# Optimization experiments

Measured on AMD Instinct MI355X. Metric: run time of the kernel, lower is better.

The kernel has to match this reference:

```python
import numpy as np
import jax
import jax.numpy as jnp
from jax import lax


D_MODEL = 1024
BATCH = 8
SEQ = 2048
DEPTH = 2

N_MIXERS = 4
GROUP_WIDTH = D_MODEL // N_MIXERS
D_MIX = N_MIXERS * GROUP_WIDTH
CONV_WIDTH = 31
POOL_WINDOWS = (2, 4, 8, 16)
POOL_GROUP = GROUP_WIDTH // len(POOL_WINDOWS)
SGU_HEADS = 4
SGU_HEAD_DIM = GROUP_WIDTH // SGU_HEADS
SGU_CHUNK = 128
ATT_HEADS = 4
HEAD_DIM = GROUP_WIDTH // ATT_HEADS
KV_DIM = HEAD_DIM
ROPE_DIM = HEAD_DIM // 4
ROPE_THETA = 500000.0
CMP_BLOCK = 32
CMP_STRIDE = 16
SLC_BLOCK = 64
N_SELECT = 8
N_LOCAL = 2
WINDOW = 512
Q_BLOCK = 128
N_BRANCH = 3
D_FF = 4 * D_MODEL
NORM_EPS = 1e-6
NEG_INF = -1e30
FORCE_SCORE = 1e9
IN_WIDTHS = (GROUP_WIDTH, GROUP_WIDTH, GROUP_WIDTH, GROUP_WIDTH, GROUP_WIDTH, ATT_HEADS * HEAD_DIM, KV_DIM, KV_DIM, KV_DIM, KV_DIM, KV_DIM, KV_DIM, ATT_HEADS * N_BRANCH)
D_IN = 5 * GROUP_WIDTH + ATT_HEADS * HEAD_DIM + 6 * KV_DIM + ATT_HEADS * N_BRANCH


def rms_norm(x, g):
    xf = x.astype(jnp.float32)
    y = xf * lax.rsqrt(jnp.mean(xf * xf, axis=-1, keepdims=True) + NORM_EPS)
    return (y * g.astype(jnp.float32)).astype(x.dtype)


def layer_norm(x, g, b):
    xf = x.astype(jnp.float32)
    mu = jnp.mean(xf, axis=-1, keepdims=True)
    var = jnp.mean(jnp.square(xf - mu), axis=-1, keepdims=True)
    y = (xf - mu) * lax.rsqrt(var + NORM_EPS)
    return (y * g.astype(jnp.float32) + b.astype(jnp.float32)).astype(x.dtype)


def rope(x, pos):
    half = ROPE_DIM // 2
    inv = ROPE_THETA ** (-jnp.arange(half, dtype=jnp.float32) * 2.0 / ROPE_DIM)
    ang = pos.astype(jnp.float32)[..., None] * inv
    cos = jnp.cos(ang)[:, :, None, :]
    sin = jnp.sin(ang)[:, :, None, :]
    xf = x.astype(jnp.float32)
    x1 = xf[..., :half]
    x2 = xf[..., half:ROPE_DIM]
    out = jnp.concatenate([x1 * cos - x2 * sin, x2 * cos + x1 * sin, xf[..., ROPE_DIM:]], axis=-1)
    return out.astype(x.dtype)


def conv_group(a, gate, w, b, ln_g, ln_b):
    h = a * jax.nn.sigmoid(gate)
    c = h.shape[-1]
    h = lax.conv_general_dilated(h, w[:, None, :], window_strides=(1,), padding=[(CONV_WIDTH - 1, 0)], dimension_numbers=('NWC', 'WIO', 'NWC'), feature_group_count=c) + b
    return jax.nn.silu(layer_norm(h, ln_g, ln_b))


def pool_group(p, w, scale):
    bsz, s, c = p.shape
    cs = jnp.pad(jnp.cumsum(p.astype(jnp.float32), axis=1), ((0, 0), (1, 0), (0, 0)))
    t = jnp.arange(s)
    outs = []
    for gi, win in enumerate(POOL_WINDOWS):
        sl = slice(gi * POOL_GROUP, (gi + 1) * POOL_GROUP)
        lo = jnp.maximum(t + 1 - win, 0)
        total = cs[:, 1:, sl] - cs[:, lo, sl]
        count = (t + 1 - lo).astype(jnp.float32)[None, :, None]
        mixed = (total / count - p[..., sl].astype(jnp.float32)).astype(p.dtype)
        outs.append(jnp.einsum('bsc,cd->bsd', mixed, w[gi]))
    return jnp.concatenate(outs, axis=-1) * scale


def sgu_group(u, v, ln_g, ln_b, w_s, b_s):
    bsz, s, c = u.shape
    u = jax.nn.gelu(u)
    v = layer_norm(jax.nn.gelu(v), ln_g, ln_b)
    nc = s // SGU_CHUNK
    v = v.reshape(bsz, nc, SGU_CHUNK, SGU_HEADS, SGU_HEAD_DIM)
    mask = jnp.tril(jnp.ones((SGU_CHUNK, SGU_CHUNK), dtype=bool))
    w = jnp.where(mask[None], w_s, 0)
    mixed = jnp.einsum('hts,bcshd->bcthd', w, v) + jnp.transpose(b_s)[None, None, :, :, None]
    return u * mixed.reshape(bsz, s, c)


def nsa_group(q, kc, vc, ks, vs, kw, vw, gates, positions, pe_k, w1_k, w2_k, pe_v, w1_v, w2_v):
    bsz, s, _ = q.shape
    scale = HEAD_DIM ** -0.5
    t = jnp.arange(s)
    q = rope(q.reshape(bsz, s, ATT_HEADS, HEAD_DIM), positions)

    n_cmp = (s - CMP_BLOCK) // CMP_STRIDE + 1
    blk_start = jnp.arange(n_cmp) * CMP_STRIDE
    blk_end = blk_start + CMP_BLOCK - 1
    blk_idx = blk_start[:, None] + jnp.arange(CMP_BLOCK)[None, :]

    def compress(xx, pe, w1, w2):
        xb = xx[:, blk_idx] + pe
        hid = jax.nn.gelu(jnp.einsum('bnf,fd->bnd', xb.reshape(bsz, n_cmp, CMP_BLOCK * KV_DIM), w1))
        return jnp.einsum('bnd,de->bne', hid, w2)

    k_cmp = compress(kc, pe_k, w1_k, w2_k)
    v_cmp = compress(vc, pe_v, w1_v, w2_v)
    k_cmp = rope(k_cmp[:, :, None], positions[:, blk_end])[:, :, 0]
    s_cmp = jnp.einsum('bthd,bnd->bhtn', q, k_cmp).astype(jnp.float32) * scale
    cmp_mask = blk_end[None, :] <= t[:, None]
    p_cmp = jax.nn.softmax(jnp.where(cmp_mask, s_cmp, NEG_INF), axis=-1) * cmp_mask
    o_cmp = jnp.einsum('bhtn,bnd->bthd', p_cmp.astype(v_cmp.dtype), v_cmp)

    n_slc = s // SLC_BLOCK
    k_sel = min(N_SELECT, n_slc)
    slc_start = jnp.arange(n_slc) * SLC_BLOCK
    overlap = jnp.clip(jnp.minimum(blk_start[:, None] + CMP_BLOCK, slc_start[None, :] + SLC_BLOCK) - jnp.maximum(blk_start[:, None], slc_start[None, :]), 0).astype(jnp.float32) / CMP_STRIDE
    imp = jnp.einsum('bhtn,nj->btj', p_cmp, overlap)
    q_blk = t // SLC_BLOCK
    j = jnp.arange(n_slc)
    back = q_blk[:, None] - j[None, :]
    forced = (j[None, :] == 0) | ((back >= 0) & (back < N_LOCAL))
    imp = jnp.where(forced, FORCE_SCORE, jnp.where(back < 0, -1.0, imp))
    _, sel = lax.top_k(imp, k_sel)

    k_blocks = rope(ks[:, :, None], positions)[:, :, 0].reshape(bsz, n_slc, SLC_BLOCK, KV_DIM)
    v_blocks = vs.reshape(bsz, n_slc, SLC_BLOCK, KV_DIM)
    nq = s // Q_BLOCK

    def slc_chunk(args):
        qc, sc, tc = args
        kg = jax.vmap(lambda kb, ix: kb[ix])(k_blocks, sc)
        vg = jax.vmap(lambda vb, ix: vb[ix])(v_blocks, sc)
        sco = jnp.einsum('bqhd,bqkld->bhqkl', qc, kg).astype(jnp.float32) * scale
        kpos = sc[..., None] * SLC_BLOCK + jnp.arange(SLC_BLOCK)
        mask = (kpos <= tc[None, :, None, None])[:, None]
        sco = jnp.where(mask, sco, NEG_INF).reshape(bsz, ATT_HEADS, Q_BLOCK, k_sel * SLC_BLOCK)
        p = jax.nn.softmax(sco, axis=-1).reshape(bsz, ATT_HEADS, Q_BLOCK, k_sel, SLC_BLOCK)
        return jnp.einsum('bhqkl,bqkld->bqhd', p.astype(vg.dtype), vg)

    q_chunks = jnp.transpose(q.reshape(bsz, nq, Q_BLOCK, ATT_HEADS, HEAD_DIM), (1, 0, 2, 3, 4))
    sel_chunks = jnp.transpose(sel.reshape(bsz, nq, Q_BLOCK, k_sel), (1, 0, 2, 3))
    o_slc = lax.map(slc_chunk, (q_chunks, sel_chunks, t.reshape(nq, Q_BLOCK)))
    o_slc = jnp.transpose(o_slc, (1, 0, 2, 3, 4)).reshape(bsz, s, ATT_HEADS, HEAD_DIM)

    kw_r = rope(kw[:, :, None], positions)[:, :, 0]
    pad = ((0, 0), (WINDOW, 0), (0, 0))
    kw_p = jnp.pad(kw_r, pad)
    vw_p = jnp.pad(vw, pad)
    span = WINDOW + Q_BLOCK
    band = jnp.arange(nq)[:, None] * Q_BLOCK + jnp.arange(span)[None, :]
    kb = kw_p[:, band]
    vb = vw_p[:, band]
    qb = q.reshape(bsz, nq, Q_BLOCK, ATT_HEADS, HEAD_DIM)
    sco = jnp.einsum('bcqhd,bckd->bhcqk', qb, kb).astype(jnp.float32) * scale
    kpos = band - WINDOW
    diff = t.reshape(nq, Q_BLOCK)[:, :, None] - kpos[:, None, :]
    wmask = (kpos[:, None, :] >= 0) & (diff >= 0) & (diff < WINDOW)
    p = jax.nn.softmax(jnp.where(wmask, sco, NEG_INF), axis=-1)
    o_win = jnp.einsum('bhcqk,bckd->bcqhd', p.astype(vb.dtype), vb).reshape(bsz, s, ATT_HEADS, HEAD_DIM)

    g = jax.nn.sigmoid(gates.reshape(bsz, s, ATT_HEADS, N_BRANCH))
    o = g[..., 0:1] * o_cmp + g[..., 1:2] * o_slc + g[..., 2:3] * o_win
    return o.reshape(bsz, s, ATT_HEADS * HEAD_DIM)


def setup_inputs(seed: int = 0) -> dict:
    key = jax.random.key(seed)
    keys = iter(jax.random.split(key, 32))
    f32 = jnp.float32
    L = DEPTH

    def nrm(shape, scale):
        return jax.random.normal(next(keys), shape, f32) * scale

    def gain(shape):
        return 1.0 + nrm(shape, 0.05)

    x = jax.random.normal(next(keys), (BATCH, SEQ, D_MODEL), f32)
    positions = jnp.arange(SEQ, dtype=jnp.int32)[None, :] + jax.random.randint(next(keys), (BATCH, 1), 0, 4096, dtype=jnp.int32)
    return {
        'x': x,
        'positions': positions,
        'pre_mix_norm': gain((L, D_MODEL)),
        'post_mix_norm': gain((L, D_MODEL)),
        'pre_ffn_norm': gain((L, D_MODEL)),
        'post_ffn_norm': gain((L, D_MODEL)),
        'w_in': nrm((L, D_MODEL, D_IN), D_MODEL ** -0.5),
        'conv_w': nrm((L, CONV_WIDTH, GROUP_WIDTH), CONV_WIDTH ** -0.5),
        'conv_b': nrm((L, GROUP_WIDTH), 0.02),
        'conv_ln_g': gain((L, GROUP_WIDTH)),
        'conv_ln_b': nrm((L, GROUP_WIDTH), 0.02),
        'pool_w': nrm((L, len(POOL_WINDOWS), POOL_GROUP, POOL_GROUP), POOL_GROUP ** -0.5),
        'pool_scale': 1.0 + nrm((L, GROUP_WIDTH), 0.1),
        'sgu_ln_g': gain((L, GROUP_WIDTH)),
        'sgu_ln_b': nrm((L, GROUP_WIDTH), 0.02),
        'sgu_w': nrm((L, SGU_HEADS, SGU_CHUNK, SGU_CHUNK), SGU_CHUNK ** -0.5),
        'sgu_b': 1.0 + nrm((L, SGU_HEADS, SGU_CHUNK), 0.05),
        'cmp_k_pe': nrm((L, CMP_BLOCK, KV_DIM), 0.1),
        'cmp_k_w1': nrm((L, CMP_BLOCK * KV_DIM, KV_DIM), (CMP_BLOCK * KV_DIM) ** -0.5),
        'cmp_k_w2': nrm((L, KV_DIM, KV_DIM), KV_DIM ** -0.5),
        'cmp_v_pe': nrm((L, CMP_BLOCK, KV_DIM), 0.1),
        'cmp_v_w1': nrm((L, CMP_BLOCK * KV_DIM, KV_DIM), (CMP_BLOCK * KV_DIM) ** -0.5),
        'cmp_v_w2': nrm((L, KV_DIM, KV_DIM), KV_DIM ** -0.5),
        'w_out': nrm((L, D_MIX, D_MODEL), D_MIX ** -0.5),
        'ffn_w1': nrm((L, D_MODEL, D_FF), D_MODEL ** -0.5),
        'ffn_w2': nrm((L, D_FF, D_MODEL), D_FF ** -0.5),
    }


def reference(x, positions, pre_mix_norm, post_mix_norm, pre_ffn_norm, post_ffn_norm, w_in, conv_w, conv_b, conv_ln_g, conv_ln_b, pool_w, pool_scale, sgu_ln_g, sgu_ln_b, sgu_w, sgu_b, cmp_k_pe, cmp_k_w1, cmp_k_w2, cmp_v_pe, cmp_v_w1, cmp_v_w2, w_out, ffn_w1, ffn_w2):
    splits = np.cumsum(IN_WIDTHS)[:-1].tolist()
    for l in range(DEPTH):
        h = rms_norm(x, pre_mix_norm[l])
        z = jnp.einsum('bsd,de->bse', h, w_in[l])
        (c_val, c_gate, p_in, s_u, s_v, q, kc, vc, ks, vs, kw, vw, g) = jnp.split(z, splits, axis=-1)
        y_conv = conv_group(c_val, c_gate, conv_w[l], conv_b[l], conv_ln_g[l], conv_ln_b[l])
        y_pool = pool_group(p_in, pool_w[l], pool_scale[l])
        y_sgu = sgu_group(s_u, s_v, sgu_ln_g[l], sgu_ln_b[l], sgu_w[l], sgu_b[l])
        y_nsa = nsa_group(q, kc, vc, ks, vs, kw, vw, g, positions, cmp_k_pe[l], cmp_k_w1[l], cmp_k_w2[l], cmp_v_pe[l], cmp_v_w1[l], cmp_v_w2[l])
        mix = jnp.concatenate([y_conv, y_pool, y_sgu, y_nsa], axis=-1)
        x = x + rms_norm(jnp.einsum('bse,ed->bsd', mix, w_out[l]), post_mix_norm[l])
        h = rms_norm(x, pre_ffn_norm[l])
        f = jnp.square(jax.nn.relu(jnp.einsum('bsd,df->bsf', h, ffn_w1[l])))
        x = x + rms_norm(jnp.einsum('bsf,fd->bsd', f, ffn_w2[l]), post_ffn_norm[l])
    return x
```

## Files before the change

### kernel.hip

```cpp
#include <hip/hip_runtime.h>
#include <hip/hip_cooperative_groups.h>
#include <cstdio>
#include <cstdint>
namespace cg = cooperative_groups;
namespace pg8 {
#define PG8_LAS __attribute__((address_space(3)))
typedef unsigned short bf16_t;
typedef short bf16x8 __attribute__((ext_vector_type(8)));
typedef float f32x4 __attribute__((ext_vector_type(4)));
typedef unsigned u32x4 __attribute__((ext_vector_type(4)));
constexpr int BM = 256, BK = 64, HALF = 128, HTB = HALF * BK * 2  , STAGE_BYTES = 8 * HTB, NXCD = 8, WGM = 8;

__host__ __device__ __forceinline__ int lds_byte(int r, int c) { const int st = (r >> 4) * 2 + (c >> 5), rr = r & 15, cc = c & 31, ob = rr * 64 + cc * 2; return st * 1024 + (ob ^ (((ob >> 9) & 1) << 5)); }
__host__ __device__ __forceinline__ void stage_rc(int b, int& R, int& C) { const int st = b / 1024, sb = b % 1024, swz = sb ^ (((sb >> 9) & 1) << 5); R = (st >> 1) * 16 + swz / 64; C = (st & 1) * 32 + (swz % 64) / 2; }
__host__ __device__ __forceinline__ int perm32(int rho) { const int n = rho >> 4, i = rho & 15; return 8 * (i >> 2) + 4 * n + (i & 3); }

struct Unit { int pm, pn; };
struct Gemm { const bf16_t* A; const bf16_t* Bt; int M, N, K; };

struct StaticOrder {
    int nM, nN, nwg, G, c;
    __host__ __device__ void init(int M, int N, int G_, int c_) { nM = M / BM; nN = N / BM; nwg = nM * nN; G = G_; c = c_; }
    __host__ __device__ bool next(int i, Unit& u) const {
        const long L = (long)i * G + c; if (L >= nwg) return false;
        int wgid = (int)L; { const int q = nwg / NXCD, r = nwg % NXCD, xcd = wgid % NXCD, off = wgid / NXCD; wgid = (xcd < r ? xcd * (q + 1) : r * (q + 1) + (xcd - r) * q) + off; }
        const int nig = WGM * nN, gid = wgid / nig, fm = gid * WGM, gsz = (nM - fm) < WGM ? (nM - fm) : WGM;
        u.pm = fm + ((wgid % nig) % gsz); u.pn = (wgid % nig) / gsz; return true;
    }
    __device__ __forceinline__ void a_ready(const Unit&) const {}
    __device__ __forceinline__ void done(const Unit&) const {}
};

__device__ __forceinline__ unsigned cvt_pk_bf16(float lo, float hi) { unsigned r; asm volatile("v_cvt_pk_bf16_f32 %0, %1, %2" : "=v"(r) : "v"(lo), "v"(hi)); return r; }
typedef float f32x2 __attribute__((ext_vector_type(2)));
template <int ACT  > struct EpiBf16 {
    static constexpr bool PERM = true, AFTER_DRAIN = false;
    bf16_t* O; int ldc;
    __device__ __forceinline__ void operator()(const f32x4 (&acc)[2][2][4][2], const Unit& u, int wr, int wc, int fr, int fq) const {
        const int row0 = u.pm * BM + wr * 64 + fr; const int col0 = u.pn * BM + wc * 32 + 8 * fq;
#pragma unroll
        for (int ai = 0; ai < 2; ++ai)
#pragma unroll
            for (int m = 0; m < 4; ++m) { bf16_t* rowp = O + (size_t)(row0 + ai * HALF + m * 16) * ldc + col0;
#pragma unroll
                for (int bj = 0; bj < 2; ++bj) { f32x4 v0 = acc[ai][bj][m][0], v1 = acc[ai][bj][m][1];
                    if (ACT == 2) {
#pragma unroll
                        for (int j = 0; j < 4; ++j) { const float a = v0[j] > 0.f ? v0[j] : 0.f, b = v1[j] > 0.f ? v1[j] : 0.f; v0[j] = a * a; v1[j] = b * b; } }
                    u32x4 w; w.x = cvt_pk_bf16(v0[0], v0[1]); w.y = cvt_pk_bf16(v0[2], v0[3]); w.z = cvt_pk_bf16(v1[0], v1[1]); w.w = cvt_pk_bf16(v1[2], v1[3]);
                    *(u32x4*)(rowp + bj * HALF) = w; } }
    }
};
struct EpiF32 {
    static constexpr bool PERM = false, AFTER_DRAIN = false;
    float* O; int ldc;
    __device__ __forceinline__ void operator()(const f32x4 (&acc)[2][2][4][2], const Unit& u, int wr, int wc, int fr, int fq) const {
        const int row0 = u.pm * BM + wr * 64 + fr; const int col0 = u.pn * BM + wc * 32 + 4 * fq;
#pragma unroll
        for (int ai = 0; ai < 2; ++ai)
#pragma unroll
            for (int m = 0; m < 4; ++m) { float* rowp = O + (size_t)(row0 + ai * HALF + m * 16) * ldc + col0;
#pragma unroll
                for (int bj = 0; bj < 2; ++bj)
#pragma unroll
                    for (int n = 0; n < 2; ++n) *(f32x4*)(rowp + bj * HALF + n * 16) = acc[ai][bj][m][n]; }
    }
};
template <class Epi, class Sched, bool ALIGN_EPI = false, bool SP2 = false>
__device__ __forceinline__ void gemm_phase(PG8_LAS unsigned char* lds, const Gemm g, const Sched& S, const Epi& E) {
    int tid_ = threadIdx.x; asm volatile("" : "+v"(tid_)); const int tid = tid_, wid = __builtin_amdgcn_readfirstlane(tid >> 6), lane = tid & 63, wr = wid >> 2, wc = wid & 3, fr = lane & 15, fq = lane >> 4;
    const int K = g.K, nt = K / BK;
    unsigned voffA[2], voffB[2];
#pragma unroll
    for (int i = 0; i < 2; ++i) { int R, C; stage_rc(tid * 16 + i * 8192, R, C); const int Rb = Epi::PERM ? ((R & ~31) + perm32(R & 31)) : R;
        voffA[i] = (unsigned)(R * K + C) * 2u; voffB[i] = (unsigned)(Rb * K + C) * 2u; }
    const size_t kstep = (size_t)(BK * 2);
    const size_t hstep = (size_t)HALF * K * 2;
    const size_t tstep = 2 * hstep;
    const unsigned ldsw = (unsigned)wid * 1024u;
    const int aoff = lds_byte(wr * 64 + fr, fq * 8), boff = lds_byte(wc * 32 + fr, fq * 8);
#define PG8_SA(b, h) (((b) * 2 + (h)) * HTB)
#define PG8_SB(b, h) ((4 + (b) * 2 + (h)) * HTB)
#define PG8_STAGE(bufoff, gbase, voff) do { _Pragma("unroll") for (int _i = 0; _i < 2; ++_i) \
        __builtin_amdgcn_global_load_lds((const unsigned*)((const char*)(gbase) + (voff)[_i]), (PG8_LAS unsigned*)(lds + (bufoff) + ldsw + _i * 8192), 16, 0, 0); } while (0)
#define PG8_LDA(dst, b, h) do { _Pragma("unroll") for (int m = 0; m < 4; ++m) _Pragma("unroll") for (int k = 0; k < 2; ++k) dst[m][k] = *(const PG8_LAS bf16x8*)(lds + PG8_SA(b, h) + aoff + m * 2048 + k * 1024); } while (0)
#define PG8_LDB(dst, b, h) do { _Pragma("unroll") for (int n = 0; n < 2; ++n) _Pragma("unroll") for (int k = 0; k < 2; ++k) dst[n][k] = *(const PG8_LAS bf16x8*)(lds + PG8_SB(b, h) + boff + n * 2048 + k * 1024); } while (0)
#define PG8_MMA(ai, bj, At, Bt) do { __builtin_amdgcn_s_setprio(1); _Pragma("unroll") for (int m = 0; m < 4; ++m) _Pragma("unroll") for (int n = 0; n < 2; ++n) _Pragma("unroll") for (int k = 0; k < 2; ++k) \
        acc[ai][bj][m][n] = __builtin_amdgcn_mfma_f32_16x16x32_bf16(Bt[n][k], At[m][k], acc[ai][bj][m][n], 0, 0, 0); __builtin_amdgcn_s_setprio(0); } while (0)
#define PG8_WAIT_V(n) asm volatile("s_waitcnt vmcnt(" #n ")" ::: "memory")
#define PG8_WAIT_L(n) asm volatile("s_waitcnt lgkmcnt(" #n ")" ::: "memory")
#define PG8_BAR __builtin_amdgcn_s_barrier()
#define PG8_SCHED __builtin_amdgcn_sched_barrier(0)
    Unit cur, nxt; int ui = 0;
    if (!S.next(0, cur)) return;
    f32x4 acc[2][2][4][2];
#pragma unroll
    for (int a = 0; a < 2; ++a)
#pragma unroll
        for (int b = 0; b < 2; ++b)
#pragma unroll
            for (int m = 0; m < 4; ++m)
#pragma unroll
                for (int n = 0; n < 2; ++n) acc[a][b][m][n] = (f32x4){0.f, 0.f, 0.f, 0.f};
    bf16x8 At[4][2], B0[2][2], B1[2][2];
    const char* cA = (const char*)g.A + (size_t)cur.pm * tstep; const char* cB = (const char*)g.Bt + (size_t)cur.pn * tstep;
    S.a_ready(cur);
    if constexpr (SP2) {
        PG8_STAGE(PG8_SB(0, 0), cB, voffB); PG8_STAGE(PG8_SB(0, 1), cB + hstep, voffB); PG8_STAGE(PG8_SA(0, 0), cA, voffA); PG8_STAGE(PG8_SA(0, 1), cA + hstep, voffA);
        if (wr == 1) PG8_BAR;
        PG8_WAIT_V(2); PG8_BAR;
        PG8_STAGE(PG8_SB(1, 0), cB + kstep, voffB); PG8_STAGE(PG8_SA(1, 0), cA + kstep, voffA); PG8_STAGE(PG8_SB(1, 1), cB + hstep + kstep, voffB);
        PG8_WAIT_V(6); PG8_BAR;
    } else {
        PG8_STAGE(PG8_SB(0, 0), cB, voffB); PG8_STAGE(PG8_SA(0, 0), cA, voffA); PG8_STAGE(PG8_SB(0, 1), cB + hstep, voffB); PG8_STAGE(PG8_SA(0, 1), cA + hstep, voffA);
        if (wr == 1) PG8_BAR;
        PG8_WAIT_V(4); PG8_BAR;
        PG8_STAGE(PG8_SB(1, 0), cB + kstep, voffB); PG8_STAGE(PG8_SA(1, 0), cA + kstep, voffA); PG8_STAGE(PG8_SB(1, 1), cB + hstep + kstep, voffB);
        PG8_WAIT_V(6); PG8_BAR;
    }
    for (;;) {
        const bool has_next = S.next(ui + 1, nxt);
        const char* nA = has_next ? (const char*)g.A + (size_t)nxt.pm * tstep : cA; const char* nB = has_next ? (const char*)g.Bt + (size_t)nxt.pn * tstep : cB;
        for (int t = 0; t < nt; t += 2) {
            const bool last = (t == nt - 2);
            const char* a1 = cA + (size_t)(t + 1) * kstep;
            const char* a2 = last ? nA : cA + (size_t)(t + 2) * kstep; const char* b2 = last ? nB : cB + (size_t)(t + 2) * kstep;
            const char* a3 = a2 + kstep; const char* b3 = b2 + kstep;
            if (last && has_next) S.a_ready(nxt);
            if constexpr (SP2) {
            PG8_LDB(B0, 0, 0); PG8_LDB(B1, 0, 1); PG8_SCHED; PG8_LDA(At, 0, 0); PG8_STAGE(PG8_SA(1, 1), a1 + hstep, voffA);
            PG8_WAIT_V(8); PG8_WAIT_L(0); PG8_BAR; PG8_MMA(0, 0, At, B0); PG8_MMA(0, 1, At, B1); PG8_BAR; PG8_SCHED;
            PG8_LDA(At, 0, 1); PG8_STAGE(PG8_SB(0, 0), b2, voffB); PG8_STAGE(PG8_SB(0, 1), b2 + hstep, voffB); PG8_STAGE(PG8_SA(0, 0), a2, voffA);
            PG8_WAIT_V(8); PG8_WAIT_L(0); PG8_BAR; PG8_MMA(1, 0, At, B0); PG8_MMA(1, 1, At, B1); PG8_BAR; PG8_SCHED;
            PG8_LDB(B0, 1, 0); PG8_LDB(B1, 1, 1); PG8_SCHED; PG8_LDA(At, 1, 0); PG8_STAGE(PG8_SA(0, 1), a2 + hstep, voffA);
            PG8_WAIT_V(8); PG8_WAIT_L(0); PG8_BAR; PG8_MMA(0, 0, At, B0); PG8_MMA(0, 1, At, B1); PG8_BAR; PG8_SCHED;
            PG8_LDA(At, 1, 1); PG8_STAGE(PG8_SB(1, 0), b3, voffB); PG8_STAGE(PG8_SB(1, 1), b3 + hstep, voffB); PG8_STAGE(PG8_SA(1, 0), a3, voffA);
            PG8_WAIT_V(8); PG8_WAIT_L(0); PG8_BAR; PG8_MMA(1, 0, At, B0); PG8_MMA(1, 1, At, B1); PG8_BAR; PG8_SCHED;
            } else {
            PG8_LDB(B0, 0, 0); PG8_SCHED; PG8_LDA(At, 0, 0); PG8_STAGE(PG8_SA(1, 1), a1 + hstep, voffA);
            PG8_WAIT_L(8); PG8_BAR; PG8_WAIT_L(0); PG8_MMA(0, 0, At, B0); PG8_BAR; PG8_SCHED;
            PG8_LDB(B1, 0, 1); PG8_STAGE(PG8_SB(0, 0), b2, voffB);
            PG8_BAR; PG8_WAIT_L(0); PG8_MMA(0, 1, At, B1); PG8_BAR;
            PG8_LDA(At, 0, 1); PG8_STAGE(PG8_SA(0, 0), a2, voffA);
            PG8_BAR; PG8_WAIT_L(0); PG8_MMA(1, 0, At, B0); PG8_BAR; PG8_SCHED;
            PG8_STAGE(PG8_SB(0, 1), b2 + hstep, voffB);
            PG8_WAIT_V(6); PG8_BAR; PG8_MMA(1, 1, At, B1); PG8_BAR;
            PG8_LDB(B0, 1, 0); PG8_SCHED; PG8_LDA(At, 1, 0); PG8_STAGE(PG8_SA(0, 1), a2 + hstep, voffA);
            PG8_WAIT_L(8); PG8_BAR; PG8_WAIT_L(0); PG8_MMA(0, 0, At, B0); PG8_BAR; PG8_SCHED;
            PG8_LDB(B1, 1, 1); PG8_STAGE(PG8_SB(1, 0), b3, voffB);
            PG8_BAR; PG8_WAIT_L(0); PG8_MMA(0, 1, At, B1); PG8_BAR;
            PG8_LDA(At, 1, 1); PG8_STAGE(PG8_SA(1, 0), a3, voffA);
            PG8_BAR; PG8_WAIT_L(0); PG8_MMA(1, 0, At, B0); PG8_BAR; PG8_SCHED;
            PG8_STAGE(PG8_SB(1, 1), b3 + hstep, voffB);
            PG8_WAIT_V(6); PG8_BAR; PG8_MMA(1, 1, At, B1); PG8_BAR;
            }
        }
        if constexpr (ALIGN_EPI) { if (wr == 0) PG8_BAR; }
        if constexpr (!Epi::AFTER_DRAIN) { E(acc, cur, wr, wc, fr, fq); S.done(cur); }
        if (!has_next) break;
#pragma unroll
        for (int a = 0; a < 2; ++a)
#pragma unroll
            for (int b = 0; b < 2; ++b)
#pragma unroll
                for (int m = 0; m < 4; ++m)
#pragma unroll
                    for (int n = 0; n < 2; ++n) acc[a][b][m][n] = (f32x4){0.f, 0.f, 0.f, 0.f};
        cur = nxt; cA = nA; cB = nB; ++ui;
        if constexpr (ALIGN_EPI) { if (wr == 1) PG8_BAR; }
    }
    PG8_WAIT_V(0);
    if constexpr (!ALIGN_EPI) { if (wr == 0) PG8_BAR; }
    PG8_BAR;
    if constexpr (Epi::AFTER_DRAIN) { E.fused(acc, cur, wr, wc, fr, fq, lds, wid, lane); S.done(cur); }
#undef PG8_SA
#undef PG8_SB
#undef PG8_STAGE
#undef PG8_LDA
#undef PG8_LDB
#undef PG8_MMA
#undef PG8_WAIT_V
#undef PG8_WAIT_L
#undef PG8_BAR
#undef PG8_SCHED
}
}

constexpr int NWAVES = 8, NTHR = 512;
constexpr int BATCH = 8, SEQ = 2048, DM = 1024, DIN = 1932, ZP = 2048, FF = 4096, DEPTH = 2;
constexpr int M = BATCH * SEQ;
constexpr float NORM_EPS = 1e-6f;
constexpr int ZC_CVAL = 0, ZC_CGATE = 256, ZC_POOL = 512, ZC_SU = 768, ZC_SV = 1024, ZC_Q = 1280, ZC_KC = 1536, ZC_VC = 1600, ZC_KS = 1664, ZC_VS = 1728, ZC_KW = 1792, ZC_VW = 1856, ZC_G = 1920;
constexpr int MC_CONV = 0, MC_POOL = 256, MC_SGU = 512, MC_NSA = 768;
constexpr size_t MiB = 1u << 20, KiB = 1u << 10;
constexpr size_t WS_WIN = 1 * MiB, WS_WOUT = 9 * MiB, WS_W1 = 13 * MiB, WS_W2 = 29 * MiB, WS_CW1 = 45 * MiB;
constexpr size_t WS_SGUW = 46 * MiB, WS_POOLW = 46 * MiB + 256 * KiB, WS_C0 = 46 * MiB + 384 * KiB, WS_COS = 46 * MiB + 512 * KiB, WS_SIN = 47 * MiB;
constexpr size_t WS_KCMP = 47 * MiB + 512 * KiB, WS_VCMP = 47 * MiB + 640 * KiB;
constexpr size_t WS_XNA = 48 * MiB, WS_Y2 = 48 * MiB;
constexpr size_t WS_Z = 128 * MiB, WS_Y1 = 128 * MiB;
constexpr size_t WS_MIX = 192 * MiB, WS_XNB = 224 * MiB;
constexpr size_t WS_F = 128 * MiB, WS_END = 256 * MiB;
constexpr int LDS_BYTES = 147456;
constexpr int LDS_CTL_OFF = 131072;
constexpr size_t WS_BAR = 0, BAR_ZERO_BYTES = 16384;

typedef unsigned short bf16;
typedef unsigned v4u __attribute__((ext_vector_type(4)));
typedef unsigned v2u __attribute__((ext_vector_type(2)));
typedef float f32x4 __attribute__((ext_vector_type(4)));
typedef float f32x2 __attribute__((ext_vector_type(2)));
typedef short bf16x8 __attribute__((ext_vector_type(8)));
typedef short s16x4 __attribute__((ext_vector_type(4)));
#define LAS __attribute__((address_space(3)))
#define MFMA16(a, b, c) __builtin_amdgcn_mfma_f32_16x16x32_bf16((a), (b), (c), 0, 0, 0)

__device__ __forceinline__ unsigned f2bf(float f) { unsigned u = __builtin_bit_cast(unsigned, f); return (u + 0x7fffu + ((u >> 16) & 1u)) >> 16; }
__device__ __forceinline__ unsigned pk2(float lo, float hi) { return f2bf(lo) | (f2bf(hi) << 16); }
__device__ __forceinline__ float bflo(unsigned w) { return __builtin_bit_cast(float, w << 16); }
__device__ __forceinline__ float bfhi(unsigned w) { return __builtin_bit_cast(float, w & 0xffff0000u); }
__device__ __forceinline__ float wave_sum(float v) {
#pragma unroll
    for (int o = 1; o < 64; o <<= 1) v += __shfl_xor(v, o);
    return v;
}
__device__ __forceinline__ float sigmoidf_(float x) { return 1.0f / (1.0f + __expf(-x)); }
__device__ __forceinline__ float gelu_tanh(float x) {
    const float y = 0.7978845608028654f * (x + 0.044715f * x * x * x);
    const float t = 1.0f - 2.0f / (__expf(2.0f * y) + 1.0f);
    return 0.5f * x * (1.0f + t);
}

#define RLX_AGENT __ATOMIC_RELAXED, __HIP_MEMORY_SCOPE_AGENT
#define XB_TMO      128
#define XB_XCNT(j)  (256  + 64 * (j))
#define XB_XSUB(j)  (1280 + 64 * (j))
#define XB_XGEN(j)  (2304 + 64 * (j))
#define XB_TOP      3328
#define XB_TOPGEN   3392
#define XCD_BAR_WORDS 3456
#define XB_SPIN_CAP (1u << 18)

__device__ __forceinline__ unsigned xb_ld(unsigned* p)              { return __hip_atomic_load(p, __ATOMIC_RELAXED, __HIP_MEMORY_SCOPE_AGENT); }
__device__ __forceinline__ unsigned xb_add(unsigned* p, unsigned v) { return __hip_atomic_fetch_add(p, v, __ATOMIC_RELAXED, __HIP_MEMORY_SCOPE_AGENT); }
__device__ __forceinline__ unsigned xb_xcc_id() { return (unsigned)__builtin_amdgcn_s_getreg((3 << 11) | 20) & 0xFu; }
#define XB_SPIN(cond, bar) do { unsigned _sp = 0; while (cond) { __builtin_amdgcn_s_sleep(1); \
    if ((++_sp & 255u) == 0u) { if (xb_ld(&(bar)[XB_TMO])) break; if (_sp > XB_SPIN_CAP) { atomicAdd(&(bar)[XB_TMO], 1u); break; } } } } while (0)

struct XcdBarrier {
    unsigned* bar; unsigned x;
    volatile LAS unsigned* st;
};

__device__ __forceinline__ XcdBarrier xcd_barrier_post(unsigned* bar, volatile LAS unsigned* st) {
    XcdBarrier b; b.bar = bar; b.x = xb_xcc_id(); b.st = st;
    if (threadIdx.x == 0) (void)xb_add(&bar[XB_XCNT(b.x)], 1u);
    return b;
}
__device__ __forceinline__ void xcd_barrier_complete(unsigned* bar, unsigned x, unsigned& nloc, unsigned& nx) {
    const unsigned G = gridDim.x * gridDim.y * gridDim.z;
    unsigned sum, cnt, mine, sp = 0u;
    for (;;) {
        sum = 0u; cnt = 0u; mine = 0u;
#pragma unroll
        for (unsigned j = 0; j < 16; ++j) { const unsigned c = xb_ld(&bar[XB_XCNT(j)]); sum += c; cnt += (c > 0u) ? 1u : 0u; mine = (j == x) ? c : mine; }
        if (sum == G) break;
        __builtin_amdgcn_s_sleep(1);
        if ((++sp & 255u) == 0u) { if (xb_ld(&bar[XB_TMO])) break; if (sp > XB_SPIN_CAP) { atomicAdd(&bar[XB_TMO], 1u); break; } }
    }
    nloc = mine > 0u ? mine : 1u; nx = cnt > 0u ? cnt : 1u;
}

__device__ __forceinline__ void xcd_barrier(const XcdBarrier& b) {
    asm volatile("s_waitcnt vmcnt(0)" ::: "memory");
    __syncthreads();
    if (threadIdx.x == 0) {
        unsigned* bar = b.bar;
        __builtin_amdgcn_s_waitcnt(0);
        unsigned nloc = b.st[0], nx = b.st[1];
        if (nloc == 0u) { xcd_barrier_complete(bar, b.x, nloc, nx); b.st[0] = nloc; b.st[1] = nx; }
        const unsigned old = xb_add(&bar[XB_XSUB(b.x)], 1u);
        const unsigned gen = old / nloc;
        if (old + 1u == (gen + 1u) * nloc) {
            __builtin_amdgcn_fence(__ATOMIC_RELEASE, "agent");
            asm volatile("s_waitcnt vmcnt(0)" ::: "memory");
            const unsigned og = xb_add(&bar[XB_TOP], 1u);
            const unsigned tg = og / nx;
            if (og + 1u == (tg + 1u) * nx) xb_add(&bar[XB_TOPGEN], 1u);
            else XB_SPIN(xb_ld(&bar[XB_TOPGEN]) == tg, bar);
            __builtin_amdgcn_fence(__ATOMIC_ACQUIRE, "agent");
            xb_add(&bar[XB_XGEN(b.x)], 1u);
            asm volatile("s_waitcnt vmcnt(0)" ::: "memory");
        } else {
            XB_SPIN(xb_ld(&bar[XB_XGEN(b.x)]) == gen, bar);
            __builtin_amdgcn_fence(__ATOMIC_ACQUIRE, "agent");
            asm volatile("s_waitcnt vmcnt(0)" ::: "memory");
        }
    }
    __syncthreads();
}

struct Args { const void* in[26]; float* out; unsigned char* ws; int ph_lo, ph_hi; };
typedef const __attribute__((address_space(4))) Args CA;
__device__ __forceinline__ CA* get_args() { CA* p = (CA*)__builtin_amdgcn_kernarg_segment_ptr(); asm volatile("" : "+s"(p)); return p; }
#define ARGS (*get_args())

struct Ctx {
    unsigned char* lds; unsigned char* ws;
    int tid, lane, wave, G, bid;
};

__device__ __forceinline__ Ctx fresh(const Ctx& C0) { Ctx C = C0; int t = C0.tid; asm volatile("" : "+v"(t)); C.tid = t; C.lane = t & 63; C.wave = __builtin_amdgcn_readfirstlane(t >> 6); int b = C0.bid; asm volatile("" : "+s"(b)); C.bid = b; unsigned char* w = C0.ws; asm volatile("" : "+s"(w)); C.ws = w; return C; }
__device__ __forceinline__ void p0_transpose_item(const float* W, int K, int Nsrc, int Npad, bf16* WT, float* scr, int item, int lane) {
    const int nblk = Npad / 32, kb = item / nblk, nb = item % nblk, k0 = 64 * kb, n0 = 32 * nb;
    const int nn = n0 + (lane & 31);
#pragma unroll 8
    for (int i = 0; i < 32; ++i) { const int kk = 2 * i + (lane >> 5); scr[kk * 33 + (lane & 31)] = (nn < Nsrc) ? W[(size_t)(k0 + kk) * Nsrc + nn] : 0.f; }
    asm volatile("s_waitcnt lgkmcnt(0)" ::: "memory");
    const int c = lane & 7;
#pragma unroll
    for (int j = 0; j < 4; ++j) { const int n = (lane >> 3) + 8 * j; const float* s = scr + (8 * c) * 33 + n;
        v4u o; o.x = pk2(s[0 * 33], s[1 * 33]); o.y = pk2(s[2 * 33], s[3 * 33]); o.z = pk2(s[4 * 33], s[5 * 33]); o.w = pk2(s[6 * 33], s[7 * 33]);
        *(v4u*)(WT + (size_t)(n0 + n) * K + k0 + 8 * c) = o; }
    asm volatile("s_waitcnt lgkmcnt(0)" ::: "memory");
}
__device__ __forceinline__ void norm_row(const float* y, const float* xin, float* xout, const float* gpost, const float* gnext, bf16* xn, int lane) {
    f32x4 v[4];
#pragma unroll
    for (int j = 0; j < 4; ++j) v[j] = *((const f32x4*)xin + lane + 64 * j);
    if (y) {
        f32x4 yv[4]; float s = 0.f;
#pragma unroll
        for (int j = 0; j < 4; ++j) { yv[j] = *((const f32x4*)y + lane + 64 * j); s += (yv[j].x * yv[j].x + yv[j].y * yv[j].y) + (yv[j].z * yv[j].z + yv[j].w * yv[j].w); }
        const float r = 1.0f / sqrtf(wave_sum(s) * (1.f / DM) + NORM_EPS);
#pragma unroll
        for (int j = 0; j < 4; ++j) { const f32x4 g = *((const f32x4*)gpost + lane + 64 * j); v[j] = v[j] + yv[j] * r * g; *((f32x4*)xout + lane + 64 * j) = v[j]; }
    }
    if (gnext) {
        float s = 0.f;
#pragma unroll
        for (int j = 0; j < 4; ++j) s += (v[j].x * v[j].x + v[j].y * v[j].y) + (v[j].z * v[j].z + v[j].w * v[j].w);
        const float r = 1.0f / sqrtf(wave_sum(s) * (1.f / DM) + NORM_EPS);
#pragma unroll
        for (int j = 0; j < 4; ++j) { const f32x4 g = *((const f32x4*)gnext + lane + 64 * j); const f32x4 o = v[j] * r * g;
            v2u w; w.x = pk2(o.x, o.y); w.y = pk2(o.z, o.w); *((v2u*)xn + lane + 64 * j) = w; }
    }
}
__device__ __forceinline__ void norm_phase(const Ctx& C, const float* Y, const float* xin, float* xout, const float* gpost, const float* gnext, bf16* XN) {
    const int gw = C.bid * NWAVES + C.wave, NGW = C.G * NWAVES;
    for (int m = gw; m < M; m += NGW) norm_row(Y ? Y + (size_t)m * DM : nullptr, xin + (size_t)m * DM, xout ? xout + (size_t)m * DM : nullptr, gpost, gnext, XN + (size_t)m * DM, C.lane);
}

__device__ __forceinline__ void p0_prologue(const Ctx& C, CA& A) {
    float* scr = (float*)(C.lds + C.wave * 16384);
    unsigned char* ws = C.ws;
    const int gw = C.bid * NWAVES + C.wave, NGW = C.G * NWAVES;
    constexpr int I_IN = (DM / 64) * (ZP / 32), I_OUT = (DM / 64) * (DM / 32), I_1 = (DM / 64) * (FF / 32), I_2 = (FF / 64) * (DM / 32), I_CW = (2048 / 64) * (64 / 32), I_PW = 2;
    constexpr int PER_L = I_IN + I_OUT + I_1 + I_2 + 2 * I_CW + 4 * I_PW;
    for (int it = gw; it < DEPTH * PER_L; it += NGW) {
        const int l = it / PER_L; int r = it % PER_L;
        if (r < I_IN) { p0_transpose_item((const float*)A.in[6] + (size_t)l * DM * DIN, DM, DIN, ZP, (bf16*)(ws + WS_WIN) + (size_t)l * ZP * DM, scr, r, C.lane); continue; } r -= I_IN;
        if (r < I_OUT) { p0_transpose_item((const float*)A.in[23] + (size_t)l * DM * DM, DM, DM, DM, (bf16*)(ws + WS_WOUT) + (size_t)l * DM * DM, scr, r, C.lane); continue; } r -= I_OUT;
        if (r < I_1) { p0_transpose_item((const float*)A.in[24] + (size_t)l * DM * FF, DM, FF, FF, (bf16*)(ws + WS_W1) + (size_t)l * FF * DM, scr, r, C.lane); continue; } r -= I_1;
        if (r < I_2) { p0_transpose_item((const float*)A.in[25] + (size_t)l * FF * DM, FF, DM, DM, (bf16*)(ws + WS_W2) + (size_t)l * DM * FF, scr, r, C.lane); continue; } r -= I_2;
        if (r < 2 * I_CW) { const int kv = r / I_CW; p0_transpose_item((const float*)A.in[kv ? 21 : 18] + (size_t)l * 2048 * 64, 2048, 64, 64, (bf16*)(ws + WS_CW1) + (size_t)(l * 2 + kv) * 64 * 2048, scr, r % I_CW, C.lane); continue; } r -= 2 * I_CW;
        { const int gi = r / I_PW; p0_transpose_item((const float*)A.in[11] + (size_t)(l * 4 + gi) * 4096, 64, 64, 64, (bf16*)(ws + WS_POOLW) + (size_t)(l * 4 + gi) * 4096, scr, r % I_PW, C.lane); }
    }
    { const float* sw = (const float*)A.in[15]; bf16* dst = (bf16*)(ws + WS_SGUW);
      for (int i = C.bid * NTHR + C.tid; i < DEPTH * 4 * 128 * 128; i += C.G * NTHR) { const int s = i & 127, t = (i >> 7) & 127; dst[i] = (bf16)f2bf(s <= t ? sw[i] : 0.f); } }
    if (gw < DEPTH * 2 * 8) { const int l = gw >> 4, kv = (gw >> 3) & 1, eg = gw & 7; const float* pe = (const float*)A.in[kv ? 20 : 17] + (size_t)l * 2048; const float* w1 = (const float*)A.in[kv ? 21 : 18] + (size_t)l * 2048 * 64 + eg * 8;
        f32x4 a0 = (f32x4){0.f, 0.f, 0.f, 0.f}, a1 = (f32x4){0.f, 0.f, 0.f, 0.f};
#pragma unroll 8
        for (int i = 0; i < 32; ++i) { const int k = C.lane * 32 + i; const float p = pe[k]; a0 = a0 + *(const f32x4*)(w1 + (size_t)k * 64) * p; a1 = a1 + *(const f32x4*)(w1 + (size_t)k * 64 + 4) * p; }
        float r[8] = {a0.x, a0.y, a0.z, a0.w, a1.x, a1.y, a1.z, a1.w};
#pragma unroll
        for (int j = 0; j < 8; ++j) r[j] = wave_sum(r[j]);
        if (C.lane == 0) { float* dst = (float*)(ws + WS_C0) + (l * 2 + kv) * 64 + eg * 8;
#pragma unroll
            for (int j = 0; j < 8; ++j) dst[j] = r[j]; } }
    { const int* pos = (const int*)A.in[1]; float* ct = (float*)(ws + WS_COS); float* st = (float*)(ws + WS_SIN);
      for (int i = C.bid * NTHR + C.tid; i < M * 8; i += C.G * NTHR) { const int m = i >> 3, k = i & 7;
          const double inv = k == 0 ? 1.0 : k == 1 ? 0.19392274474868576 : k == 2 ? 0.03760603093086393 : k == 3 ? 0.007292664737217109 : k == 4 ? 0.001414213562373095 : k == 5 ? 0.0002742481756762073 : k == 6 ? 5.318295896944988e-05 : 1.031338537721246e-05;
          const double rev = (double)pos[m] * inv * 0.15915494309189535; const float fr = (float)(rev - floor(rev));
          ct[i] = __builtin_amdgcn_cosf(fr); st[i] = __builtin_amdgcn_sinf(fr); } }
    norm_phase(C, nullptr, (const float*)A.in[0], nullptr, nullptr, (const float*)A.in[2], (bf16*)(ws + WS_XNB));
}

__device__ __forceinline__ void unpack8(const v4u w, float* f) { f[0] = bflo(w.x); f[1] = bfhi(w.x); f[2] = bflo(w.y); f[3] = bfhi(w.y); f[4] = bflo(w.z); f[5] = bfhi(w.z); f[6] = bflo(w.w); f[7] = bfhi(w.w); }

__device__ __forceinline__ void conv_unit(const Ctx& C, CA& A, int l, int u) {
    const int b = u >> 5, t0 = (u & 31) * 64, tid = C.tid;
    float* hb = (float*)C.lds;
    const bf16* Z = (const bf16*)(C.ws + WS_Z) + (size_t)b * SEQ * ZP;
    for (int r = tid >> 5; r < 94; r += 16) {
        const int t = t0 - 30 + r, c8 = (tid & 31) * 8; float hv[8];
        if (t >= 0) { const v4u a = *(const v4u*)(Z + (size_t)t * ZP + ZC_CVAL + c8), gt = *(const v4u*)(Z + (size_t)t * ZP + ZC_CGATE + c8); float av[8], gv[8]; unpack8(a, av); unpack8(gt, gv);
#pragma unroll
            for (int j = 0; j < 8; ++j) hv[j] = av[j] * sigmoidf_(gv[j]); }
        else {
#pragma unroll
            for (int j = 0; j < 8; ++j) hv[j] = 0.f; }
        *(f32x4*)(hb + r * 256 + c8) = (f32x4){hv[0], hv[1], hv[2], hv[3]}; *(f32x4*)(hb + r * 256 + c8 + 4) = (f32x4){hv[4], hv[5], hv[6], hv[7]};
    }
    __syncthreads();
    const int c = tid & 255, base = (tid >> 8) * 32;
    const float* cw = (const float*)A.in[7] + (size_t)l * 31 * 256; const float bias = ((const float*)A.in[8])[l * 256 + c];
    float w[31];
#pragma unroll
    for (int k = 0; k < 31; ++k) w[k] = cw[k * 256 + c];
    float o[32];
#pragma unroll
    for (int ch = 0; ch < 4; ++ch) {
        float hv[38];
#pragma unroll
        for (int r = 0; r < 38; ++r) hv[r] = hb[(base + ch * 8 + r) * 256 + c];
#pragma unroll
        for (int i = 0; i < 8; ++i) { float acc = bias;
#pragma unroll
            for (int k = 0; k < 31; ++k) acc += w[k] * hv[i + k];
            o[ch * 8 + i] = acc; }
    }
    __syncthreads();
    float* ob = (float*)C.lds;
#pragma unroll
    for (int i = 0; i < 32; ++i) ob[(base + i) * 256 + c] = o[i];
    __syncthreads();
    const f32x4 g = *((const f32x4*)((const float*)A.in[9] + l * 256) + C.lane), bb = *((const f32x4*)((const float*)A.in[10] + l * 256) + C.lane);
    bf16* MIX = (bf16*)(C.ws + WS_MIX);
#pragma unroll 2
    for (int i = 0; i < 8; ++i) { const int tok = C.wave * 8 + i; f32x4 v = *((const f32x4*)(ob + tok * 256) + C.lane);
        const float mu = wave_sum((v.x + v.y) + (v.z + v.w)) * (1.f / 256.f); v = v - mu;
        const float var = wave_sum((v.x * v.x + v.y * v.y) + (v.z * v.z + v.w * v.w)) * (1.f / 256.f); const float rstd = 1.0f / sqrtf(var + NORM_EPS);
        f32x4 y = v * rstd * g + bb; y.x *= sigmoidf_(y.x); y.y *= sigmoidf_(y.y); y.z *= sigmoidf_(y.z); y.w *= sigmoidf_(y.w);
        v2u wv; wv.x = pk2(y.x, y.y); wv.y = pk2(y.z, y.w); *(v2u*)(MIX + (size_t)(b * SEQ + t0 + tok) * DM + MC_CONV + C.lane * 4) = wv; }
    __syncthreads();
}

__device__ __forceinline__ void pool_unit(const Ctx& C, CA& A, int l, int u) {
    const int b = u >> 5, t0 = (u & 31) * 64, tid = C.tid, lane = C.lane;
    float* pb = (float*)C.lds;
    bf16* mb = (bf16*)(C.lds + 81920);
    const bf16* Z = (const bf16*)(C.ws + WS_Z) + (size_t)b * SEQ * ZP;
    for (int r = tid >> 5; r < 79; r += 16) {
        const int t = t0 - 15 + r, c8 = (tid & 31) * 8; float hv[8];
        if (t >= 0) { const v4u a = *(const v4u*)(Z + (size_t)t * ZP + ZC_POOL + c8); unpack8(a, hv); }
        else {
#pragma unroll
            for (int j = 0; j < 8; ++j) hv[j] = 0.f; }
        *(f32x4*)(pb + r * 256 + c8) = (f32x4){hv[0], hv[1], hv[2], hv[3]}; *(f32x4*)(pb + r * 256 + c8 + 4) = (f32x4){hv[4], hv[5], hv[6], hv[7]};
    }
    __syncthreads();
    { const int c = tid & 255, base = (tid >> 8) * 32, gi = c >> 6, win = 2 << gi;
      float s = 0.f; for (int k = 0; k < win; ++k) s += pb[(base + 15 - k) * 256 + c];
      for (int i = 0; i < 32; ++i) { const int tok = base + i; const float cur = pb[(tok + 15) * 256 + c];
          if (i > 0) s += cur - pb[(tok + 15 - win) * 256 + c];
          const int t = t0 + tok; const int cnt = (t + 1 < win) ? (t + 1) : win;
          mb[tok * 264 + c] = (bf16)f2bf(s / (float)cnt - cur); } }
    __syncthreads();
    { const int gi = C.wave >> 1, mt0 = (C.wave & 1) * 2, c16 = lane & 15, g = lane >> 4;
      const bf16* wT = (const bf16*)(C.ws + WS_POOLW) + (size_t)(l * 4 + gi) * 4096;
      f32x4 acc[2][4];
#pragma unroll
      for (int mi = 0; mi < 2; ++mi)
#pragma unroll
          for (int nt = 0; nt < 4; ++nt) acc[mi][nt] = (f32x4){0.f, 0.f, 0.f, 0.f};
#pragma unroll
      for (int ks = 0; ks < 2; ++ks) { bf16x8 mf[2];
#pragma unroll
          for (int mi = 0; mi < 2; ++mi) mf[mi] = *(const bf16x8*)(mb + ((mt0 + mi) * 16 + c16) * 264 + gi * 64 + ks * 32 + g * 8);
#pragma unroll
          for (int nt = 0; nt < 4; ++nt) { const bf16x8 wf = *(const bf16x8*)(wT + (nt * 16 + c16) * 64 + ks * 32 + g * 8);
#pragma unroll
              for (int mi = 0; mi < 2; ++mi) acc[mi][nt] = MFMA16(wf, mf[mi], acc[mi][nt]); } }
      const float* ps = (const float*)A.in[12] + l * 256 + gi * 64; bf16* MIX = (bf16*)(C.ws + WS_MIX);
#pragma unroll
      for (int mi = 0; mi < 2; ++mi)
#pragma unroll
          for (int nt = 0; nt < 4; ++nt) { const int tok = (mt0 + mi) * 16 + c16, d = nt * 16 + g * 4; const f32x4 sc = *(const f32x4*)(ps + d); const f32x4 o = acc[mi][nt] * sc;
              v2u wv; wv.x = pk2(o.x, o.y); wv.y = pk2(o.z, o.w); *(v2u*)(MIX + (size_t)(b * SEQ + t0 + tok) * DM + MC_POOL + gi * 64 + d) = wv; } }
    __syncthreads();
}

__device__ __forceinline__ void sgu_unit(const Ctx& C, CA& A, int l, int u) {
    const int b = u >> 5, ck = (u & 31) >> 1, hp = u & 1, t0 = ck * 128, lane = C.lane, w = C.wave;
    bf16* vT = (bf16*)C.lds;
    const bf16* Z = (const bf16*)(C.ws + WS_Z) + (size_t)(b * SEQ + t0) * ZP;
    { const f32x4 g = *((const f32x4*)((const float*)A.in[13] + l * 256) + lane), bb = *((const f32x4*)((const float*)A.in[14] + l * 256) + lane);
#pragma unroll 2
      for (int i = 0; i < 16; ++i) { const int tok = w * 16 + i; const v2u raw = *(const v2u*)(Z + (size_t)tok * ZP + ZC_SV + lane * 4);
          f32x4 v = (f32x4){gelu_tanh(bflo(raw.x)), gelu_tanh(bfhi(raw.x)), gelu_tanh(bflo(raw.y)), gelu_tanh(bfhi(raw.y))};
          const float mu = wave_sum((v.x + v.y) + (v.z + v.w)) * (1.f / 256.f); v = v - mu;
          const float var = wave_sum((v.x * v.x + v.y * v.y) + (v.z * v.z + v.w * v.w)) * (1.f / 256.f); const float rstd = 1.0f / sqrtf(var + NORM_EPS);
          const f32x4 y = v * rstd * g + bb;
          if ((lane >> 5) == hp) { const int cl = (lane & 31) * 4; vT[(cl + 0) * 136 + tok] = (bf16)f2bf(y.x); vT[(cl + 1) * 136 + tok] = (bf16)f2bf(y.y); vT[(cl + 2) * 136 + tok] = (bf16)f2bf(y.z); vT[(cl + 3) * 136 + tok] = (bf16)f2bf(y.w); } } }
    __syncthreads();
    { const int c16 = lane & 15, g = lane >> 4, nks = ((16 * w + 15) >> 5) + 1, tok = w * 16 + c16;
      bf16* MIX = (bf16*)(C.ws + WS_MIX);
#pragma unroll
      for (int hh = 0; hh < 2; ++hh) { const int h = hp * 2 + hh; const bf16* Wh = (const bf16*)(C.ws + WS_SGUW) + (size_t)(l * 4 + h) * 128 * 128;
          f32x4 acc[4];
#pragma unroll
          for (int dt = 0; dt < 4; ++dt) acc[dt] = (f32x4){0.f, 0.f, 0.f, 0.f};
#pragma unroll
          for (int ks = 0; ks < 4; ++ks) if (ks < nks) { const bf16x8 wf = *(const bf16x8*)(Wh + (size_t)tok * 128 + ks * 32 + g * 8);
#pragma unroll
              for (int dt = 0; dt < 4; ++dt) { const bf16x8 vf = *(const bf16x8*)(vT + (hh * 64 + dt * 16 + c16) * 136 + ks * 32 + g * 8); acc[dt] = MFMA16(vf, wf, acc[dt]); } }
          const float bias = ((const float*)A.in[16])[(l * 4 + h) * 128 + tok];
#pragma unroll
          for (int dt = 0; dt < 4; ++dt) { const int d = dt * 16 + g * 4; const v2u raw = *(const v2u*)(Z + (size_t)tok * ZP + ZC_SU + h * 64 + d);
              const float o0 = gelu_tanh(bflo(raw.x)) * (acc[dt][0] + bias), o1 = gelu_tanh(bfhi(raw.x)) * (acc[dt][1] + bias), o2 = gelu_tanh(bflo(raw.y)) * (acc[dt][2] + bias), o3 = gelu_tanh(bfhi(raw.y)) * (acc[dt][3] + bias);
              v2u wv; wv.x = pk2(o0, o1); wv.y = pk2(o2, o3); *(v2u*)(MIX + (size_t)(b * SEQ + t0 + tok) * DM + MC_SGU + h * 64 + d) = wv; } } }
    __syncthreads();
}

__device__ __forceinline__ void cmp_unit(const Ctx& C, CA& A, int l, int u) {
    const int b = u >> 4, kv = (u >> 3) & 1, nt = u & 7, lane = C.lane, w = C.wave, tid = C.tid;
    const int c16 = lane & 15, g = lane >> 4, n = nt * 16 + c16;
    const bf16* Z = (const bf16*)(C.ws + WS_Z) + (size_t)b * SEQ * ZP + (kv ? ZC_VC : ZC_KC);
    const bf16* W1T = (const bf16*)(C.ws + WS_CW1) + (size_t)(l * 2 + kv) * 64 * 2048;
    f32x4 acc[4];
#pragma unroll
    for (int et = 0; et < 4; ++et) acc[et] = (f32x4){0.f, 0.f, 0.f, 0.f};
#pragma unroll
    for (int i = 0; i < 8; ++i) { const int ll = 4 * w + (i >> 1), d0 = (i & 1) * 32;
        bf16x8 xf = (bf16x8){0, 0, 0, 0, 0, 0, 0, 0};
        if (n < 127) xf = *(const bf16x8*)(Z + (size_t)(16 * n + ll) * ZP + d0 + g * 8);
#pragma unroll
        for (int et = 0; et < 4; ++et) { const bf16x8 wf = *(const bf16x8*)(W1T + (size_t)(et * 16 + c16) * 2048 + ll * 64 + d0 + g * 8); acc[et] = MFMA16(wf, xf, acc[et]); } }
    float* red = (float*)C.lds;
    float* hid = (float*)(C.lds + 34816);
    float* ob = (float*)(C.lds + 34816 + 4160);
#pragma unroll
    for (int et = 0; et < 4; ++et)
#pragma unroll
        for (int j = 0; j < 4; ++j) red[(w * 64 + et * 16 + g * 4 + j) * 17 + c16] = acc[et][j];
    __syncthreads();
    const float* c0 = (const float*)(C.ws + WS_C0) + (l * 2 + kv) * 64;
#pragma unroll
    for (int q = 0; q < 2; ++q) { const int idx = tid + 512 * q, e = idx & 63, nl = idx >> 6; float s = c0[e];
#pragma unroll
        for (int ww = 0; ww < 8; ++ww) s += red[(ww * 64 + e) * 17 + nl];
        hid[nl * 65 + e] = gelu_tanh(s); }
    __syncthreads();
    const int nl = tid >> 5, e2 = (tid & 31) * 2;
    { const float* w2 = (const float*)A.in[kv ? 22 : 19] + (size_t)l * 4096; float o0 = 0.f, o1 = 0.f;
      for (int e = 0; e < 64; ++e) { const float hv = hid[nl * 65 + e]; const f32x2 wv = *(const f32x2*)(w2 + e * 64 + e2); o0 += hv * wv.x; o1 += hv * wv.y; }
      ob[nl * 64 + e2] = o0; ob[nl * 64 + e2 + 1] = o1; }
    __syncthreads();
    { const int nn = nt * 16 + nl; float v0 = ob[nl * 64 + e2], v1 = ob[nl * 64 + e2 + 1];
      if (nn >= 127) { v0 = 0.f; v1 = 0.f; }
      else if (kv == 0 && e2 < 16) { const size_t tr = (size_t)(b * SEQ + 16 * nn + 31) * 8; const float* ct = (const float*)(C.ws + WS_COS) + tr; const float* st = (const float*)(C.ws + WS_SIN) + tr;
#pragma unroll
          for (int q = 0; q < 2; ++q) { const int e = e2 + q, i = e & 7; const float x1 = ob[nl * 64 + i], x2 = ob[nl * 64 + i + 8], cc = ct[i], ss = st[i];
              const float r = (e < 8) ? (x1 * cc - x2 * ss) : (x2 * cc + x1 * ss); if (q == 0) v0 = r; else v1 = r; } }
      bf16* dst = (bf16*)(C.ws + (kv ? WS_VCMP : WS_KCMP)) + (size_t)(b * 128 + nn) * 64 + e2;
      *(unsigned*)dst = pk2(v0, v1); }
    __syncthreads();
}

__device__ __forceinline__ void rope_pass(const Ctx& C) {
    bf16* Z = (bf16*)(C.ws + WS_Z); const float* ct = (const float*)(C.ws + WS_COS); const float* st = (const float*)(C.ws + WS_SIN);
    for (int idx = C.bid * NTHR + C.tid; idx < M * 6; idx += C.G * NTHR) { const int m = idx / 6, vec = idx - m * 6;
        const int col = vec < 4 ? ZC_Q + vec * 64 : (vec == 4 ? ZC_KS : ZC_KW);
        bf16* p = Z + (size_t)m * ZP + col; const v4u a = *(const v4u*)p, bq = *(const v4u*)(p + 8); float x1[8], x2[8], cc[8], ss[8]; unpack8(a, x1); unpack8(bq, x2);
        { const f32x4 c0 = *(const f32x4*)(ct + (size_t)m * 8), c1 = *(const f32x4*)(ct + (size_t)m * 8 + 4), s0 = *(const f32x4*)(st + (size_t)m * 8), s1 = *(const f32x4*)(st + (size_t)m * 8 + 4);
          cc[0] = c0.x; cc[1] = c0.y; cc[2] = c0.z; cc[3] = c0.w; cc[4] = c1.x; cc[5] = c1.y; cc[6] = c1.z; cc[7] = c1.w; ss[0] = s0.x; ss[1] = s0.y; ss[2] = s0.z; ss[3] = s0.w; ss[4] = s1.x; ss[5] = s1.y; ss[6] = s1.z; ss[7] = s1.w; }
        float y1[8], y2[8];
#pragma unroll
        for (int i = 0; i < 8; ++i) { y1[i] = x1[i] * cc[i] - x2[i] * ss[i]; y2[i] = x2[i] * cc[i] + x1[i] * ss[i]; }
        v4u o1, o2; o1.x = pk2(y1[0], y1[1]); o1.y = pk2(y1[2], y1[3]); o1.z = pk2(y1[4], y1[5]); o1.w = pk2(y1[6], y1[7]); o2.x = pk2(y2[0], y2[1]); o2.y = pk2(y2[2], y2[3]); o2.z = pk2(y2[4], y2[5]); o2.w = pk2(y2[6], y2[7]);
        *(v4u*)p = o1; *(v4u*)(p + 8) = o2; }
}

__device__ __forceinline__ int opaque(int v) { asm volatile("" : "+v"(v)); return v; }
constexpr float SM_C = 0.18033688011112042f;
constexpr float NEG_BIG = -1.0e30f;
constexpr int KV_PITCH = 72;
constexpr int A_KV = 0, KVBUF_BYTES = 2 * 64 * KV_PITCH * 2  ;
constexpr int A_KC = 2 * KVBUF_BYTES  , A_VCT = A_KC + 128 * KV_PITCH * 2  , VCT_PITCH = 136;
constexpr int A_IMP = A_VCT + 64 * VCT_PITCH * 2  , A_VAL = A_IMP + 4 * 64 * 33 * 4  , A_SEL = A_VAL + 64 * 33 * 4  , A_BL = A_SEL + 256, A_END3 = A_BL + 256;
static_assert(A_END3 <= 131072, "P3 LDS map");

__device__ __forceinline__ void attn_block(const bf16* Ks, const bf16* Vt, const bf16x8 (&qf)[2][2], f32x4 (&O)[2][4], float (&mrun)[2], float (&lrun)[2], const int (&lo)[2], const int (&hi)[2], int c16, int g) {
    f32x4 sc[2][4];
#pragma unroll
    for (int kt = 0; kt < 4; ++kt) { const bf16x8 k0 = *(const bf16x8*)(Ks + (kt * 16 + c16) * KV_PITCH + g * 8), k1 = *(const bf16x8*)(Ks + (kt * 16 + c16) * KV_PITCH + 32 + g * 8);
#pragma unroll
        for (int s = 0; s < 2; ++s) { sc[s][kt] = MFMA16(k0, qf[s][0], ((f32x4){0.f, 0.f, 0.f, 0.f})); sc[s][kt] = MFMA16(k1, qf[s][1], sc[s][kt]); } }
#pragma unroll
    for (int s = 0; s < 2; ++s) {
        float mx = NEG_BIG;
#pragma unroll
        for (int kt = 0; kt < 4; ++kt)
#pragma unroll
            for (int j = 0; j < 4; ++j) { const bool ok = (kt * 16 + j >= lo[s]) && (kt * 16 + j <= hi[s]); const float v = ok ? sc[s][kt][j] * SM_C : NEG_BIG; sc[s][kt][j] = v; mx = fmaxf(mx, v); }
        mx = fmaxf(mx, __shfl_xor(mx, 16)); mx = fmaxf(mx, __shfl_xor(mx, 32));
        const float mnew = fmaxf(mrun[s], mx); const float alpha = exp2f(mrun[s] - mnew); float ps = 0.f;
#pragma unroll
        for (int kt = 0; kt < 4; ++kt)
#pragma unroll
            for (int j = 0; j < 4; ++j) { const float v = sc[s][kt][j]; const float p = (v > -1.0e29f) ? exp2f(v - mnew) : 0.f; sc[s][kt][j] = p; ps += p; }
        ps += __shfl_xor(ps, 16); ps += __shfl_xor(ps, 32);
        lrun[s] = lrun[s] * alpha + ps; mrun[s] = mnew;
#pragma unroll
        for (int dt = 0; dt < 4; ++dt) O[s][dt] = O[s][dt] * alpha;
    }
#pragma unroll
    for (int kk = 0; kk < 2; ++kk) { bf16x8 pf[2];
#pragma unroll
        for (int s = 0; s < 2; ++s) { const f32x4 a = sc[s][2 * kk], bq = sc[s][2 * kk + 1]; v4u t; t.x = pk2(a[0], a[1]); t.y = pk2(a[2], a[3]); t.z = pk2(bq[0], bq[1]); t.w = pk2(bq[2], bq[3]); pf[s] = __builtin_bit_cast(bf16x8, t); }
#pragma unroll
        for (int dt = 0; dt < 4; ++dt) { const bf16* vp = Vt + (dt * 16 + c16) * KV_PITCH + (2 * kk) * 16 + g * 4; const v2u v0 = *(const v2u*)vp, v1 = *(const v2u*)(vp + 16);
            v4u t; t.x = v0.x; t.y = v0.y; t.z = v1.x; t.w = v1.y; const bf16x8 vf = __builtin_bit_cast(bf16x8, t);
#pragma unroll
            for (int s = 0; s < 2; ++s) O[s][dt] = MFMA16(vf, pf[s], O[s][dt]); } }
}

__device__ __forceinline__ void attn_branch(const Ctx& C, const bf16* Zb, int type, int nb, int qb, const bf16x8 (&qf)[2][2], const float (&gate)[2], f32x4 (&out)[2][4], int th) {
    const int tid = opaque(C.tid), lane = tid & 63, c16 = lane & 15, g = lane >> 4;
    const int* bl = (const int*)(C.lds + A_BL); const unsigned* selm = (const unsigned*)(C.lds + A_SEL);
    const int kcol = type ? ZC_KS : ZC_KW, vcol = type ? ZC_VS : ZC_VW;
    const int skey = tid >> 3, soct = tid & 7;
    f32x4 O[2][4]; float mrun[2], lrun[2];
#pragma unroll
    for (int s = 0; s < 2; ++s) { mrun[s] = NEG_BIG; lrun[s] = 0.f;
#pragma unroll
        for (int dt = 0; dt < 4; ++dt) O[s][dt] = (f32x4){0.f, 0.f, 0.f, 0.f}; }
    unsigned sm[2]; sm[0] = selm[th * 32 + c16]; sm[1] = selm[th * 32 + 16 + c16];
    v4u kreg, vreg;
    if (nb > 0) { const int J = bl[0]; const bf16* src = Zb + (size_t)(J * 64 + skey) * ZP + soct * 8; kreg = *(const v4u*)(src + kcol); vreg = *(const v4u*)(src + vcol); }
    if (nb > 0) { bf16* Ks = (bf16*)(C.lds + A_KV); bf16* Vt = Ks + 64 * KV_PITCH;
        *(v4u*)(Ks + skey * KV_PITCH + soct * 8) = kreg;
        Vt[(soct * 8 + 0) * KV_PITCH + skey] = (bf16)(vreg.x & 0xffff); Vt[(soct * 8 + 1) * KV_PITCH + skey] = (bf16)(vreg.x >> 16); Vt[(soct * 8 + 2) * KV_PITCH + skey] = (bf16)(vreg.y & 0xffff); Vt[(soct * 8 + 3) * KV_PITCH + skey] = (bf16)(vreg.y >> 16);
        Vt[(soct * 8 + 4) * KV_PITCH + skey] = (bf16)(vreg.z & 0xffff); Vt[(soct * 8 + 5) * KV_PITCH + skey] = (bf16)(vreg.z >> 16); Vt[(soct * 8 + 6) * KV_PITCH + skey] = (bf16)(vreg.w & 0xffff); Vt[(soct * 8 + 7) * KV_PITCH + skey] = (bf16)(vreg.w >> 16); }
    __syncthreads();
    for (int i = 0; i < nb; ++i) {
        const int J = bl[i];
        if (i + 1 < nb) { const int Jn = bl[i + 1]; const bf16* src = Zb + (size_t)(Jn * 64 + skey) * ZP + soct * 8; kreg = *(const v4u*)(src + kcol); vreg = *(const v4u*)(src + vcol); }
        const bf16* Ks = (const bf16*)(C.lds + A_KV + (i & 1) * KVBUF_BYTES); const bf16* Vt = Ks + 64 * KV_PITCH;
        int lo[2], hi[2]; const int rel = qb - J;
#pragma unroll
        for (int s = 0; s < 2; ++s) { const int qo = th * 32 + s * 16 + c16;
            if (type == 0) { lo[s] = (rel == 8) ? qo + 1 : 0; hi[s] = (rel == 0) ? qo : 63; }
            else { const bool sel = (sm[s] >> J) & 1u; lo[s] = sel ? 0 : 200; hi[s] = sel ? ((rel == 0) ? qo : 63) : -200; }
            lo[s] -= 4 * g; hi[s] -= 4 * g; }
        attn_block(Ks, Vt, qf, O, mrun, lrun, lo, hi, c16, g);
        if (i + 1 < nb) { bf16* Kn = (bf16*)(C.lds + A_KV + ((i + 1) & 1) * KVBUF_BYTES); bf16* Vn = Kn + 64 * KV_PITCH;
            *(v4u*)(Kn + skey * KV_PITCH + soct * 8) = kreg;
            Vn[(soct * 8 + 0) * KV_PITCH + skey] = (bf16)(vreg.x & 0xffff); Vn[(soct * 8 + 1) * KV_PITCH + skey] = (bf16)(vreg.x >> 16); Vn[(soct * 8 + 2) * KV_PITCH + skey] = (bf16)(vreg.y & 0xffff); Vn[(soct * 8 + 3) * KV_PITCH + skey] = (bf16)(vreg.y >> 16);
            Vn[(soct * 8 + 4) * KV_PITCH + skey] = (bf16)(vreg.z & 0xffff); Vn[(soct * 8 + 5) * KV_PITCH + skey] = (bf16)(vreg.z >> 16); Vn[(soct * 8 + 6) * KV_PITCH + skey] = (bf16)(vreg.w & 0xffff); Vn[(soct * 8 + 7) * KV_PITCH + skey] = (bf16)(vreg.w >> 16); }
        __syncthreads();
    }
#pragma unroll
    for (int s = 0; s < 2; ++s) { const float f = lrun[s] > 0.f ? gate[s] / lrun[s] : 0.f;
#pragma unroll
        for (int dt = 0; dt < 4; ++dt) out[s][dt] = out[s][dt] + O[s][dt] * f; }
}

__device__ __forceinline__ void nsa_unit(const Ctx& C, int u) {
    const int b = u >> 5, qb = u & 31, t0 = qb * 64, tid = opaque(C.tid), lane = tid & 63, w = __builtin_amdgcn_readfirstlane(tid >> 6);
    const int h = w >> 1, th = w & 1, c16 = lane & 15, g = lane >> 4;
    const bf16* Zb = (const bf16*)(C.ws + WS_Z) + (size_t)b * SEQ * ZP;
    unsigned char* lds = C.lds;
    { const bf16* kc = (const bf16*)(C.ws + WS_KCMP) + (size_t)b * 128 * 64; const bf16* vc = (const bf16*)(C.ws + WS_VCMP) + (size_t)b * 128 * 64;
      bf16* Kc = (bf16*)(lds + A_KC); bf16* Vct = (bf16*)(lds + A_VCT);
#pragma unroll
      for (int q = 0; q < 2; ++q) { const int idx = opaque(tid) + 512 * q, key = idx >> 3, oct = idx & 7;
          const v4u kr = *(const v4u*)(kc + key * 64 + oct * 8), vr = *(const v4u*)(vc + key * 64 + oct * 8);
          *(v4u*)(Kc + key * KV_PITCH + oct * 8) = kr;
          Vct[(oct * 8 + 0) * VCT_PITCH + key] = (bf16)(vr.x & 0xffff); Vct[(oct * 8 + 1) * VCT_PITCH + key] = (bf16)(vr.x >> 16); Vct[(oct * 8 + 2) * VCT_PITCH + key] = (bf16)(vr.y & 0xffff); Vct[(oct * 8 + 3) * VCT_PITCH + key] = (bf16)(vr.y >> 16);
          Vct[(oct * 8 + 4) * VCT_PITCH + key] = (bf16)(vr.z & 0xffff); Vct[(oct * 8 + 5) * VCT_PITCH + key] = (bf16)(vr.z >> 16); Vct[(oct * 8 + 6) * VCT_PITCH + key] = (bf16)(vr.w & 0xffff); Vct[(oct * 8 + 7) * VCT_PITCH + key] = (bf16)(vr.w >> 16); }
      if (tid < 64) ((unsigned*)(lds + A_SEL))[tid] = 0u;
      const int jw0 = qb >= 8 ? qb - 8 : 0; if (tid < 16) ((int*)(lds + A_BL))[tid] = jw0 + tid; }
    bf16x8 qf[2][2]; float gt[2][3];
#pragma unroll
    for (int s = 0; s < 2; ++s) { const bf16* qrow = Zb + (size_t)(t0 + th * 32 + s * 16 + c16) * ZP;
        qf[s][0] = *(const bf16x8*)(qrow + ZC_Q + h * 64 + g * 8); qf[s][1] = *(const bf16x8*)(qrow + ZC_Q + h * 64 + 32 + g * 8);
#pragma unroll
        for (int br = 0; br < 3; ++br) { const unsigned short raw = qrow[ZC_G + h * 3 + br]; gt[s][br] = sigmoidf_(bflo((unsigned)raw)); } }
    f32x4 out[2][4];
#pragma unroll
    for (int s = 0; s < 2; ++s)
#pragma unroll
        for (int dt = 0; dt < 4; ++dt) out[s][dt] = (f32x4){0.f, 0.f, 0.f, 0.f};
    __syncthreads();
    { const bf16* Kc = (const bf16*)(lds + A_KC); const bf16* Vct = (const bf16*)(lds + A_VCT); float* imp = (float*)(lds + A_IMP);
      const int nkt = ((4 * qb + 2) >> 4) + 1;
      f32x4 sc[2][8];
#pragma unroll
      for (int kt = 0; kt < 8; ++kt) {
#pragma unroll
          for (int s = 0; s < 2; ++s) sc[s][kt] = (f32x4){0.f, 0.f, 0.f, 0.f};
          if (kt < nkt) { const bf16x8 k0 = *(const bf16x8*)(Kc + (kt * 16 + c16) * KV_PITCH + g * 8), k1 = *(const bf16x8*)(Kc + (kt * 16 + c16) * KV_PITCH + 32 + g * 8);
#pragma unroll
              for (int s = 0; s < 2; ++s) { sc[s][kt] = MFMA16(k0, qf[s][0], sc[s][kt]); sc[s][kt] = MFMA16(k1, qf[s][1], sc[s][kt]); } } }
#pragma unroll
      for (int s = 0; s < 2; ++s) { const int t = t0 + th * 32 + s * 16 + c16; const int nrel = ((t >= 31) ? ((t - 31) >> 4) : -1) - 4 * g;
          float mx = NEG_BIG;
#pragma unroll
          for (int kt = 0; kt < 8; ++kt)
#pragma unroll
              for (int j = 0; j < 4; ++j) { const float v = (kt * 16 + j <= nrel) ? sc[s][kt][j] * SM_C : NEG_BIG; sc[s][kt][j] = v; mx = fmaxf(mx, v); }
          mx = fmaxf(mx, __shfl_xor(mx, 16)); mx = fmaxf(mx, __shfl_xor(mx, 32));
          float ps = 0.f;
#pragma unroll
          for (int kt = 0; kt < 8; ++kt)
#pragma unroll
              for (int j = 0; j < 4; ++j) { const float v = sc[s][kt][j]; const float p = (v > -1.0e29f) ? exp2f(v - mx) : 0.f; sc[s][kt][j] = p; ps += p; }
          ps += __shfl_xor(ps, 16); ps += __shfl_xor(ps, 32);
          const float inv = ps > 0.f ? 1.0f / ps : 0.f;
#pragma unroll
          for (int kt = 0; kt < 8; ++kt) sc[s][kt] = sc[s][kt] * inv;
          float* irow = imp + (h * 64 + th * 32 + s * 16 + c16) * 33;
          float cprev = 0.f;
#pragma unroll
          for (int kt = 0; kt < 8; ++kt) { const f32x4 p = sc[s][kt]; const float a = 2.f * (p[0] + p[1] + p[2]) + p[3];
              const float up = __shfl(p[3], (lane + 48) & 63);
              const float pv = (g > 0) ? up : cprev; cprev = up;
              irow[kt * 4 + g] = a + pv; }
      }
      f32x4 O[2][4];
#pragma unroll
      for (int s = 0; s < 2; ++s)
#pragma unroll
          for (int dt = 0; dt < 4; ++dt) O[s][dt] = (f32x4){0.f, 0.f, 0.f, 0.f};
#pragma unroll
      for (int kk = 0; kk < 4; ++kk) if (2 * kk < nkt) { bf16x8 pf[2];
#pragma unroll
          for (int s = 0; s < 2; ++s) { const f32x4 a = sc[s][2 * kk], bq = sc[s][2 * kk + 1]; v4u t; t.x = pk2(a[0], a[1]); t.y = pk2(a[2], a[3]); t.z = pk2(bq[0], bq[1]); t.w = pk2(bq[2], bq[3]); pf[s] = __builtin_bit_cast(bf16x8, t); }
#pragma unroll
          for (int dt = 0; dt < 4; ++dt) { const bf16* vp = Vct + (dt * 16 + c16) * VCT_PITCH + (2 * kk) * 16 + g * 4; const v2u v0 = *(const v2u*)vp, v1 = *(const v2u*)(vp + 16);
              v4u t; t.x = v0.x; t.y = v0.y; t.z = v1.x; t.w = v1.y; const bf16x8 vf = __builtin_bit_cast(bf16x8, t);
#pragma unroll
              for (int s = 0; s < 2; ++s) O[s][dt] = MFMA16(vf, pf[s], O[s][dt]); } }
#pragma unroll
      for (int s = 0; s < 2; ++s)
#pragma unroll
          for (int dt = 0; dt < 4; ++dt) out[s][dt] = O[s][dt] * gt[s][0];
    }
    __syncthreads();
    { const float* imp = (const float*)(lds + A_IMP); float* val = (float*)(lds + A_VAL);
#pragma unroll
      for (int q = 0; q < 4; ++q) { const int idx = opaque(tid) + 512 * q, tok = idx >> 5, J = idx & 31; const int back = qb - J;
          float v = ((imp[(0 * 64 + tok) * 33 + J] + imp[(1 * 64 + tok) * 33 + J]) + imp[(2 * 64 + tok) * 33 + J]) + imp[(3 * 64 + tok) * 33 + J];
          if (J == 0 || (back >= 0 && back < 2)) v = 1.0e9f; else if (back < 0) v = -1.0f;
          val[tok * 33 + J] = v; } }
    __syncthreads();
    { const float* val = (const float*)(lds + A_VAL); unsigned* selm = (unsigned*)(lds + A_SEL);
#pragma unroll
      for (int q = 0; q < 4; ++q) { const int idx = opaque(tid) + 512 * q, tok = idx >> 5, J = idx & 31; const float v = val[tok * 33 + J]; int rank = 0;
          for (int j2 = 0; j2 < 32; ++j2) { const float o = val[tok * 33 + j2]; rank += (o > v || (o == v && j2 < J)) ? 1 : 0; }
          if (J <= qb && rank < 8) atomicOr(&selm[tok], 1u << J); } }
    __syncthreads();
    { const int nwin = qb >= 8 ? 9 : qb + 1; float gate[2] = {gt[0][2], gt[1][2]};
      attn_branch(C, Zb, 0, nwin, qb, qf, gate, out, th); }
    { const unsigned* selm = (const unsigned*)(lds + A_SEL); unsigned um = selm[lane];
#pragma unroll
      for (int o = 1; o < 64; o <<= 1) um |= (unsigned)__shfl_xor((int)um, o);
      um = (unsigned)__builtin_amdgcn_readfirstlane((int)um);
      const int nslc = __builtin_popcount(um);
      if (tid == 0) { int* bl = (int*)(lds + A_BL); unsigned r = um; int k = 0; while (r) { const int J = __builtin_ctz(r); r &= r - 1; bl[k++] = J; } }
      __syncthreads();
      float gate[2] = {gt[0][1], gt[1][1]};
      attn_branch(C, Zb, 1, nslc, qb, qf, gate, out, th); }
    { bf16* MIX = (bf16*)(C.ws + WS_MIX); const int lz = opaque(lane), c16 = lz & 15, g = lz >> 4;
#pragma unroll
      for (int s = 0; s < 2; ++s) { bf16* orow = MIX + (size_t)(b * SEQ + t0 + th * 32 + s * 16 + c16) * DM + MC_NSA + h * 64;
#pragma unroll
          for (int dt = 0; dt < 4; ++dt) { const f32x4 o = out[s][dt]; v2u wv; wv.x = pk2(o[0], o[1]); wv.y = pk2(o[2], o[3]); *(v2u*)(orow + dt * 16 + g * 4) = wv; } } }
    __syncthreads();
}

constexpr int N_PHASES = 1 + DEPTH * 8;
__global__ void __launch_bounds__(NTHR, 2) hybrid_fwd(Args args) {
    extern __shared__ __attribute__((aligned(16))) unsigned char lds[];
    Ctx C; C.lds = lds; C.ws = ARGS.ws; C.tid = threadIdx.x; C.lane = C.tid & 63; C.wave = __builtin_amdgcn_readfirstlane(C.tid >> 6); C.G = gridDim.x; C.bid = blockIdx.x;
    const int lo = ARGS.ph_lo, hi = ARGS.ph_hi;
    if (C.tid < 64) ((LAS unsigned*)(LAS unsigned char*)lds)[(LDS_CTL_OFF >> 2) + C.tid] = 0u;
    __syncthreads();
    const XcdBarrier bar = xcd_barrier_post((unsigned*)C.ws, (volatile LAS unsigned*)((LAS unsigned char*)lds + LDS_CTL_OFF));
    int ph = 0;
#define IN(k) (lo <= (k) && (k) < hi)
#define SEAM(k) do { if (IN(k) && IN((k) + 1)) { if ((k) == 0) cg::this_grid().sync(); else xcd_barrier(bar); } } while (0)

#ifndef NO_P0
    if (IN(0)) { const Ctx Cp = fresh(C); p0_prologue(Cp, ARGS); }
#endif

    SEAM(0);
    _Pragma("unroll") for (int l = 0; l < DEPTH; ++l) {
        ph = 1 + l * 8;

        if (IN(ph)) { const Ctx Cp = fresh(C); unsigned char* ws = Cp.ws; pg8::Gemm g{(const pg8::bf16_t*)(ws + WS_XNB), (const pg8::bf16_t*)(ws + WS_WIN) + (size_t)l * ZP * DM, M, ZP, DM}; pg8::StaticOrder S; S.init(M, ZP, Cp.G, Cp.bid);
            pg8::EpiBf16<0> E{(pg8::bf16_t*)(ws + WS_Z), ZP};
            pg8::gemm_phase<pg8::EpiBf16<0>, pg8::StaticOrder, true, true>((LAS unsigned char*)lds, g, S, E); }
        SEAM(ph); ++ph;
        if (IN(ph)) {
            const Ctx Cp = fresh(C);
#ifndef NO_CONV
            for (int u = Cp.bid; u < 256; u += Cp.G) conv_unit(Cp, ARGS, l, u);
#endif


#ifndef NO_POOL
            for (int u = Cp.bid; u < 256; u += Cp.G) pool_unit(Cp, ARGS, l, u);
#endif


#ifndef NO_SGU
            for (int u = Cp.bid; u < 256; u += Cp.G) sgu_unit(Cp, ARGS, l, u);
#endif


#ifndef NO_CMP
            for (int u = Cp.G - 1 - Cp.bid; u < 128; u += Cp.G) cmp_unit(Cp, ARGS, l, u);
#endif


#ifndef NO_ROPE
            rope_pass(Cp);
#endif

        }
        SEAM(ph); ++ph;

#ifndef NO_NSA
        if (IN(ph)) { const Ctx Cp = fresh(C); for (int u = Cp.G - 1 - Cp.bid; u >= 0 && u < 256; u += Cp.G) nsa_unit(Cp, u); }
#endif

        SEAM(ph); ++ph;
        if (IN(ph)) { const Ctx Cp = fresh(C); unsigned char* ws = Cp.ws; pg8::Gemm g{(const pg8::bf16_t*)(ws + WS_MIX), (const pg8::bf16_t*)(ws + WS_WOUT) + (size_t)l * DM * DM, M, DM, DM}; pg8::StaticOrder S; S.init(M, DM, Cp.G, Cp.bid);
            pg8::EpiF32 E{(float*)(ws + WS_Y1), DM};
            pg8::gemm_phase<pg8::EpiF32, pg8::StaticOrder, true, true>((LAS unsigned char*)lds, g, S, E); }
        SEAM(ph); ++ph;
        if (IN(ph)) { CA& A = ARGS; const Ctx Cp = fresh(C); norm_phase(Cp, (const float*)(Cp.ws + WS_Y1), (l == 0) ? (const float*)A.in[0] : (const float*)A.out, A.out, (const float*)A.in[3] + l * DM, (const float*)A.in[4] + l * DM, (bf16*)(Cp.ws + WS_XNA)); }
        SEAM(ph); ++ph;
        if (IN(ph)) { const Ctx Cp = fresh(C); unsigned char* ws = Cp.ws; pg8::Gemm g{(const pg8::bf16_t*)(ws + WS_XNA), (const pg8::bf16_t*)(ws + WS_W1) + (size_t)l * FF * DM, M, FF, DM}; pg8::StaticOrder S; S.init(M, FF, Cp.G, Cp.bid);
            pg8::EpiBf16<2> E{(pg8::bf16_t*)(ws + WS_F), FF};
            pg8::gemm_phase<pg8::EpiBf16<2>, pg8::StaticOrder, true, true>((LAS unsigned char*)lds, g, S, E); }
        SEAM(ph); ++ph;
        if (IN(ph)) { const Ctx Cp = fresh(C); unsigned char* ws = Cp.ws; pg8::Gemm g{(const pg8::bf16_t*)(ws + WS_F), (const pg8::bf16_t*)(ws + WS_W2) + (size_t)l * DM * FF, M, DM, FF}; pg8::StaticOrder S; S.init(M, DM, Cp.G, Cp.bid);
            pg8::EpiF32 E{(float*)(ws + WS_Y2), DM};
            pg8::gemm_phase<pg8::EpiF32, pg8::StaticOrder, true, true>((LAS unsigned char*)lds, g, S, E); }
        SEAM(ph); ++ph;
        if (IN(ph)) { CA& A = ARGS; const Ctx Cp = fresh(C); norm_phase(Cp, (const float*)(Cp.ws + WS_Y2), A.out, A.out, (const float*)A.in[5] + l * DM, (l + 1 < DEPTH) ? (const float*)A.in[2] + (l + 1) * DM : nullptr, (bf16*)(Cp.ws + WS_XNB)); }
        if (l + 1 < DEPTH) SEAM(ph);
    }
#undef IN
#undef SEAM
}

#ifndef MK_MULTI
#define MK_MULTI 0
#endif
extern "C" void kernel_launch(void* const* d_in, const int* in_sizes, int n_in, void* d_out, int out_size, void* d_ws, size_t ws_size, hipStream_t stream) {
    static int grid = 0;
    if (grid == 0) {
        if (n_in != 26 || out_size != M * DM || ws_size < WS_END) { fprintf(stderr, "kernel_launch: unexpected problem (n_in %d, out %d, ws %zu)\n", n_in, out_size, ws_size); grid = -1; return; }
        int dev = 0, cus = 0, per_cu = 0;
        hipGetDevice(&dev); hipDeviceGetAttribute(&cus, hipDeviceAttributeMultiprocessorCount, dev);
        if (hipFuncSetAttribute((const void*)hybrid_fwd, hipFuncAttributeMaxDynamicSharedMemorySize, LDS_BYTES) != hipSuccess) { fprintf(stderr, "kernel_launch: hipFuncSetAttribute failed\n"); grid = -1; return; }
        if (hipOccupancyMaxActiveBlocksPerMultiprocessor(&per_cu, (const void*)hybrid_fwd, NTHR, LDS_BYTES) != hipSuccess || per_cu < 1) { fprintf(stderr, "kernel_launch: occupancy query says %d\n", per_cu); per_cu = 1; }
        (void)hipGetLastError();
        grid = cus * per_cu;
        fprintf(stderr, "kernel_launch: grid %d (cus %d x %d)\n", grid, cus, per_cu);
    }
    if (grid < 0) return;
    if (hipMemsetAsync((char*)d_ws + WS_BAR, 0, BAR_ZERO_BYTES, stream) != hipSuccess) { fprintf(stderr, "kernel_launch: hipMemsetAsync failed\n"); return; }
    Args a{};
    for (int i = 0; i < 26; ++i) a.in[i] = d_in[i];
    a.out = (float*)d_out; a.ws = (unsigned char*)d_ws;
#if MK_MULTI
    for (int p = 0; p < N_PHASES; ++p) { a.ph_lo = p; a.ph_hi = p + 1; hipLaunchKernelGGL(hybrid_fwd, dim3(grid), dim3(NTHR), LDS_BYTES, stream, a); }
#else
    a.ph_lo = 0; a.ph_hi = N_PHASES;
    void* kargs[] = {&a};
    hipError_t e = hipLaunchCooperativeKernel((const void*)hybrid_fwd, dim3(grid), dim3(NTHR), kargs, LDS_BYTES, stream);
    if (e != hipSuccess) fprintf(stderr, "kernel_launch: cooperative launch failed: %s (grid %d)\n", hipGetErrorString(e), grid);
#endif
}
```

Baseline: 1.522 ms.

## Batch global loads in mixer units, specialize attention masking, add lazy softmax rescale

Conv, pool and SGU units now issue all their global loads into registers before doing any compute, so memory latency overlaps instead of serializing. The compressor stages its second weight matrix in LDS. The NSA attention block is templated by mask mode and skips rescaling unless the running max grows by more than a threshold. It also defers the cross-lane row-sum reduction to the end and uses hardware exp2 and bf16 pack intrinsics. Repeat macros for per-phase timing are added but default to one repetition; the changes raise register pressure and the lazy rescale adds some numerical risk.

```diff
diff --git a/kernel.hip b/kernel.hip
--- a/kernel.hip
+++ b/kernel.hip
@@ -391,22 +391,21 @@
     const int b = u >> 5, t0 = (u & 31) * 64, tid = C.tid;
     float* hb = (float*)C.lds;
     const bf16* Z = (const bf16*)(C.ws + WS_Z) + (size_t)b * SEQ * ZP;
-    for (int r = tid >> 5; r < 94; r += 16) {
-        const int t = t0 - 30 + r, c8 = (tid & 31) * 8; float hv[8];
-        if (t >= 0) { const v4u a = *(const v4u*)(Z + (size_t)t * ZP + ZC_CVAL + c8), gt = *(const v4u*)(Z + (size_t)t * ZP + ZC_CGATE + c8); float av[8], gv[8]; unpack8(a, av); unpack8(gt, gv);
-#pragma unroll
-            for (int j = 0; j < 8; ++j) hv[j] = av[j] * sigmoidf_(gv[j]); }
-        else {
-#pragma unroll
-            for (int j = 0; j < 8; ++j) hv[j] = 0.f; }
-        *(f32x4*)(hb + r * 256 + c8) = (f32x4){hv[0], hv[1], hv[2], hv[3]}; *(f32x4*)(hb + r * 256 + c8 + 4) = (f32x4){hv[4], hv[5], hv[6], hv[7]};
-    }
-    __syncthreads();
     const int c = tid & 255, base = (tid >> 8) * 32;
     const float* cw = (const float*)A.in[7] + (size_t)l * 31 * 256; const float bias = ((const float*)A.in[8])[l * 256 + c];
     float w[31];
 #pragma unroll
     for (int k = 0; k < 31; ++k) w[k] = cw[k * 256 + c];
+    { const int c8 = (tid & 31) * 8; v4u av[6], gv4[6];
+#pragma unroll
+      for (int i = 0; i < 6; ++i) { const int r = (tid >> 5) + 16 * i, t = t0 - 30 + r; av[i] = (v4u){0u, 0u, 0u, 0u}; gv4[i] = (v4u){0u, 0u, 0u, 0u};
+          if (r < 94 && t >= 0) { av[i] = *(const v4u*)(Z + (size_t)t * ZP + ZC_CVAL + c8); gv4[i] = *(const v4u*)(Z + (size_t)t * ZP + ZC_CGATE + c8); } }
+#pragma unroll
+      for (int i = 0; i < 6; ++i) { const int r = (tid >> 5) + 16 * i; float a8[8], g8[8], hv[8]; unpack8(av[i], a8); unpack8(gv4[i], g8);
+#pragma unroll
+          for (int j = 0; j < 8; ++j) hv[j] = a8[j] * sigmoidf_(g8[j]);
+          if (r < 94) { *(f32x4*)(hb + r * 256 + c8) = (f32x4){hv[0], hv[1], hv[2], hv[3]}; *(f32x4*)(hb + r * 256 + c8 + 4) = (f32x4){hv[4], hv[5], hv[6], hv[7]}; } } }
+    __syncthreads();
     float o[32];
 #pragma unroll
     for (int ch = 0; ch < 4; ++ch) {
@@ -440,14 +439,13 @@
     float* pb = (float*)C.lds;
     bf16* mb = (bf16*)(C.lds + 81920);
     const bf16* Z = (const bf16*)(C.ws + WS_Z) + (size_t)b * SEQ * ZP;
-    for (int r = tid >> 5; r < 79; r += 16) {
-        const int t = t0 - 15 + r, c8 = (tid & 31) * 8; float hv[8];
-        if (t >= 0) { const v4u a = *(const v4u*)(Z + (size_t)t * ZP + ZC_POOL + c8); unpack8(a, hv); }
-        else {
-#pragma unroll
-            for (int j = 0; j < 8; ++j) hv[j] = 0.f; }
-        *(f32x4*)(pb + r * 256 + c8) = (f32x4){hv[0], hv[1], hv[2], hv[3]}; *(f32x4*)(pb + r * 256 + c8 + 4) = (f32x4){hv[4], hv[5], hv[6], hv[7]};
-    }
+    { const int c8 = (tid & 31) * 8; v4u av[5];
+#pragma unroll
+      for (int i = 0; i < 5; ++i) { const int r = (tid >> 5) + 16 * i, t = t0 - 15 + r; av[i] = (v4u){0u, 0u, 0u, 0u};
+          if (r < 79 && t >= 0) av[i] = *(const v4u*)(Z + (size_t)t * ZP + ZC_POOL + c8); }
+#pragma unroll
+      for (int i = 0; i < 5; ++i) { const int r = (tid >> 5) + 16 * i; float hv[8]; unpack8(av[i], hv);
+          if (r < 79) { *(f32x4*)(pb + r * 256 + c8) = (f32x4){hv[0], hv[1], hv[2], hv[3]}; *(f32x4*)(pb + r * 256 + c8 + 4) = (f32x4){hv[4], hv[5], hv[6], hv[7]}; } } }
     __syncthreads();
     { const int c = tid & 255, base = (tid >> 8) * 32, gi = c >> 6, win = 2 << gi;
       float s = 0.f; for (int k = 0; k < win; ++k) s += pb[(base + 15 - k) * 256 + c];
@@ -485,8 +483,11 @@
     bf16* vT = (bf16*)C.lds;
     const bf16* Z = (const bf16*)(C.ws + WS_Z) + (size_t)(b * SEQ + t0) * ZP;
     { const f32x4 g = *((const f32x4*)((const float*)A.in[13] + l * 256) + lane), bb = *((const f32x4*)((const float*)A.in[14] + l * 256) + lane);
-#pragma unroll 2
-      for (int i = 0; i < 16; ++i) { const int tok = w * 16 + i; const v2u raw = *(const v2u*)(Z + (size_t)tok * ZP + ZC_SV + lane * 4);
+      v2u rawv[16];
+#pragma unroll
+      for (int i = 0; i < 16; ++i) rawv[i] = *(const v2u*)(Z + (size_t)(w * 16 + i) * ZP + ZC_SV + lane * 4);
+#pragma unroll
+      for (int i = 0; i < 16; ++i) { const int tok = w * 16 + i; const v2u raw = rawv[i];
           f32x4 v = (f32x4){gelu_tanh(bflo(raw.x)), gelu_tanh(bfhi(raw.x)), gelu_tanh(bflo(raw.y)), gelu_tanh(bfhi(raw.y))};
           const float mu = wave_sum((v.x + v.y) + (v.z + v.w)) * (1.f / 256.f); v = v - mu;
           const float var = wave_sum((v.x * v.x + v.y * v.y) + (v.z * v.z + v.w * v.w)) * (1.f / 256.f); const float rstd = 1.0f / sqrtf(var + NORM_EPS);
@@ -495,6 +496,11 @@
     __syncthreads();
     { const int c16 = lane & 15, g = lane >> 4, nks = ((16 * w + 15) >> 5) + 1, tok = w * 16 + c16;
       bf16* MIX = (bf16*)(C.ws + WS_MIX);
+      v2u uraw[2][4];
+#pragma unroll
+      for (int hh = 0; hh < 2; ++hh)
+#pragma unroll
+          for (int dt = 0; dt < 4; ++dt) uraw[hh][dt] = *(const v2u*)(Z + (size_t)tok * ZP + ZC_SU + (hp * 2 + hh) * 64 + dt * 16 + g * 4);
 #pragma unroll
       for (int hh = 0; hh < 2; ++hh) { const int h = hp * 2 + hh; const bf16* Wh = (const bf16*)(C.ws + WS_SGUW) + (size_t)(l * 4 + h) * 128 * 128;
           f32x4 acc[4];
@@ -506,7 +512,7 @@
               for (int dt = 0; dt < 4; ++dt) { const bf16x8 vf = *(const bf16x8*)(vT + (hh * 64 + dt * 16 + c16) * 136 + ks * 32 + g * 8); acc[dt] = MFMA16(vf, wf, acc[dt]); } }
           const float bias = ((const float*)A.in[16])[(l * 4 + h) * 128 + tok];
 #pragma unroll
-          for (int dt = 0; dt < 4; ++dt) { const int d = dt * 16 + g * 4; const v2u raw = *(const v2u*)(Z + (size_t)tok * ZP + ZC_SU + h * 64 + d);
+          for (int dt = 0; dt < 4; ++dt) { const int d = dt * 16 + g * 4; const v2u raw = uraw[hh][dt];
               const float o0 = gelu_tanh(bflo(raw.x)) * (acc[dt][0] + bias), o1 = gelu_tanh(bfhi(raw.x)) * (acc[dt][1] + bias), o2 = gelu_tanh(bflo(raw.y)) * (acc[dt][2] + bias), o3 = gelu_tanh(bfhi(raw.y)) * (acc[dt][3] + bias);
               v2u wv; wv.x = pk2(o0, o1); wv.y = pk2(o2, o3); *(v2u*)(MIX + (size_t)(b * SEQ + t0 + tok) * DM + MC_SGU + h * 64 + d) = wv; } } }
     __syncthreads();
@@ -529,6 +535,8 @@
     float* red = (float*)C.lds;
     float* hid = (float*)(C.lds + 34816);
     float* ob = (float*)(C.lds + 34816 + 4160);
+    float* w2s = (float*)(C.lds + 49152);
+    { const float* w2 = (const float*)A.in[kv ? 22 : 19] + (size_t)l * 4096; const f32x4 wa = *((const f32x4*)w2 + tid), wb = *((const f32x4*)w2 + 512 + tid); *((f32x4*)w2s + tid) = wa; *((f32x4*)w2s + 512 + tid) = wb; }
 #pragma unroll
     for (int et = 0; et < 4; ++et)
 #pragma unroll
@@ -542,8 +550,9 @@
         hid[nl * 65 + e] = gelu_tanh(s); }
     __syncthreads();
     const int nl = tid >> 5, e2 = (tid & 31) * 2;
-    { const float* w2 = (const float*)A.in[kv ? 22 : 19] + (size_t)l * 4096; float o0 = 0.f, o1 = 0.f;
-      for (int e = 0; e < 64; ++e) { const float hv = hid[nl * 65 + e]; const f32x2 wv = *(const f32x2*)(w2 + e * 64 + e2); o0 += hv * wv.x; o1 += hv * wv.y; }
+    { float o0 = 0.f, o1 = 0.f;
+#pragma unroll 8
+      for (int e = 0; e < 64; ++e) { const float hv = hid[nl * 65 + e]; const f32x2 wv = *(const f32x2*)(w2s + e * 64 + e2); o0 += hv * wv.x; o1 += hv * wv.y; }
       ob[nl * 64 + e2] = o0; ob[nl * 64 + e2 + 1] = o1; }
     __syncthreads();
     { const int nn = nt * 16 + nl; float v0 = ob[nl * 64 + e2], v1 = ob[nl * 64 + e2 + 1];
@@ -580,7 +589,11 @@
 constexpr int A_IMP = A_VCT + 64 * VCT_PITCH * 2  , A_VAL = A_IMP + 4 * 64 * 33 * 4  , A_SEL = A_VAL + 64 * 33 * 4  , A_BL = A_SEL + 256, A_END3 = A_BL + 256;
 static_assert(A_END3 <= 131072, "P3 LDS map");
 
-__device__ __forceinline__ void attn_block(const bf16* Ks, const bf16* Vt, const bf16x8 (&qf)[2][2], f32x4 (&O)[2][4], float (&mrun)[2], float (&lrun)[2], const int (&lo)[2], const int (&hi)[2], int c16, int g) {
+typedef float f32x2_t __attribute__((ext_vector_type(2))); typedef __bf16 bf16x2_t __attribute__((ext_vector_type(2)));
+__device__ __forceinline__ unsigned cvtpk(float lo, float hi) { f32x2_t v = {lo, hi}; bf16x2_t b = __builtin_convertvector(v, bf16x2_t); return __builtin_bit_cast(unsigned, b); }
+constexpr float M_INIT = -1.0e29f;
+template <int MODE>
+__device__ __forceinline__ void attn_block(const bf16* Ks, const bf16* Vt, const bf16x8 (&qf)[2][2], f32x4 (&O)[2][4], float (&mrun)[2], float (&lpart)[2], const int (&lo)[2], const int (&hi)[2], const bool (&selok)[2], int c16, int g) {
     f32x4 sc[2][4];
 #pragma unroll
     for (int kt = 0; kt < 4; ++kt) { const bf16x8 k0 = *(const bf16x8*)(Ks + (kt * 16 + c16) * KV_PITCH + g * 8), k1 = *(const bf16x8*)(Ks + (kt * 16 + c16) * KV_PITCH + 32 + g * 8);
@@ -592,22 +605,28 @@
 #pragma unroll
         for (int kt = 0; kt < 4; ++kt)
 #pragma unroll
-            for (int j = 0; j < 4; ++j) { const bool ok = (kt * 16 + j >= lo[s]) && (kt * 16 + j <= hi[s]); const float v = ok ? sc[s][kt][j] * SM_C : NEG_BIG; sc[s][kt][j] = v; mx = fmaxf(mx, v); }
-        mx = fmaxf(mx, __shfl_xor(mx, 16)); mx = fmaxf(mx, __shfl_xor(mx, 32));
-        const float mnew = fmaxf(mrun[s], mx); const float alpha = exp2f(mrun[s] - mnew); float ps = 0.f;
+            for (int j = 0; j < 4; ++j) { float v = sc[s][kt][j];
+                if (MODE == 1) v = selok[s] ? v : NEG_BIG;
+                if (MODE == 2) v = ((kt * 16 + j >= lo[s]) && (kt * 16 + j <= hi[s])) ? v : NEG_BIG;
+                sc[s][kt][j] = v; mx = fmaxf(mx, v); }
+        if (__any(mx * SM_C > mrun[s] + 8.0f)) {
+            mx = fmaxf(mx, __shfl_xor(mx, 16)); mx = fmaxf(mx, __shfl_xor(mx, 32));
+            const float mnew = fmaxf(mrun[s], mx * SM_C); const float alpha = __builtin_amdgcn_exp2f(mrun[s] - mnew);
+            lpart[s] *= alpha; mrun[s] = mnew;
+#pragma unroll
+            for (int dt = 0; dt < 4; ++dt) O[s][dt] = O[s][dt] * alpha;
+        }
+        const float nm = -mrun[s]; float ps = 0.f;
 #pragma unroll
         for (int kt = 0; kt < 4; ++kt)
 #pragma unroll
-            for (int j = 0; j < 4; ++j) { const float v = sc[s][kt][j]; const float p = (v > -1.0e29f) ? exp2f(v - mnew) : 0.f; sc[s][kt][j] = p; ps += p; }
-        ps += __shfl_xor(ps, 16); ps += __shfl_xor(ps, 32);
-        lrun[s] = lrun[s] * alpha + ps; mrun[s] = mnew;
-#pragma unroll
-        for (int dt = 0; dt < 4; ++dt) O[s][dt] = O[s][dt] * alpha;
+            for (int j = 0; j < 4; ++j) { const float p = __builtin_amdgcn_exp2f(__builtin_fmaf(sc[s][kt][j], SM_C, nm)); sc[s][kt][j] = p; ps += p; }
+        lpart[s] += ps;
     }
 #pragma unroll
     for (int kk = 0; kk < 2; ++kk) { bf16x8 pf[2];
 #pragma unroll
-        for (int s = 0; s < 2; ++s) { const f32x4 a = sc[s][2 * kk], bq = sc[s][2 * kk + 1]; v4u t; t.x = pk2(a[0], a[1]); t.y = pk2(a[2], a[3]); t.z = pk2(bq[0], bq[1]); t.w = pk2(bq[2], bq[3]); pf[s] = __builtin_bit_cast(bf16x8, t); }
+        for (int s = 0; s < 2; ++s) { const f32x4 a = sc[s][2 * kk], bq = sc[s][2 * kk + 1]; v4u t; t.x = cvtpk(a[0], a[1]); t.y = cvtpk(a[2], a[3]); t.z = cvtpk(bq[0], bq[1]); t.w = cvtpk(bq[2], bq[3]); pf[s] = __builtin_bit_cast(bf16x8, t); }
 #pragma unroll
         for (int dt = 0; dt < 4; ++dt) { const bf16* vp = Vt + (dt * 16 + c16) * KV_PITCH + (2 * kk) * 16 + g * 4; const v2u v0 = *(const v2u*)vp, v1 = *(const v2u*)(vp + 16);
             v4u t; t.x = v0.x; t.y = v0.y; t.z = v1.x; t.w = v1.y; const bf16x8 vf = __builtin_bit_cast(bf16x8, t);
@@ -620,38 +639,37 @@
     const int* bl = (const int*)(C.lds + A_BL); const unsigned* selm = (const unsigned*)(C.lds + A_SEL);
     const int kcol = type ? ZC_KS : ZC_KW, vcol = type ? ZC_VS : ZC_VW;
     const int skey = tid >> 3, soct = tid & 7;
-    f32x4 O[2][4]; float mrun[2], lrun[2];
-#pragma unroll
-    for (int s = 0; s < 2; ++s) { mrun[s] = NEG_BIG; lrun[s] = 0.f;
+    f32x4 O[2][4]; float mrun[2], lpart[2];
+#pragma unroll
+    for (int s = 0; s < 2; ++s) { mrun[s] = M_INIT; lpart[s] = 0.f;
 #pragma unroll
         for (int dt = 0; dt < 4; ++dt) O[s][dt] = (f32x4){0.f, 0.f, 0.f, 0.f}; }
     unsigned sm[2]; sm[0] = selm[th * 32 + c16]; sm[1] = selm[th * 32 + 16 + c16];
     v4u kreg, vreg;
-    if (nb > 0) { const int J = bl[0]; const bf16* src = Zb + (size_t)(J * 64 + skey) * ZP + soct * 8; kreg = *(const v4u*)(src + kcol); vreg = *(const v4u*)(src + vcol); }
-    if (nb > 0) { bf16* Ks = (bf16*)(C.lds + A_KV); bf16* Vt = Ks + 64 * KV_PITCH;
-        *(v4u*)(Ks + skey * KV_PITCH + soct * 8) = kreg;
-        Vt[(soct * 8 + 0) * KV_PITCH + skey] = (bf16)(vreg.x & 0xffff); Vt[(soct * 8 + 1) * KV_PITCH + skey] = (bf16)(vreg.x >> 16); Vt[(soct * 8 + 2) * KV_PITCH + skey] = (bf16)(vreg.y & 0xffff); Vt[(soct * 8 + 3) * KV_PITCH + skey] = (bf16)(vreg.y >> 16);
-        Vt[(soct * 8 + 4) * KV_PITCH + skey] = (bf16)(vreg.z & 0xffff); Vt[(soct * 8 + 5) * KV_PITCH + skey] = (bf16)(vreg.z >> 16); Vt[(soct * 8 + 6) * KV_PITCH + skey] = (bf16)(vreg.w & 0xffff); Vt[(soct * 8 + 7) * KV_PITCH + skey] = (bf16)(vreg.w >> 16); }
+#define STAGE_KV(Kd, Vd) do { *(v4u*)((Kd) + skey * KV_PITCH + soct * 8) = kreg; \
+        (Vd)[(soct * 8 + 0) * KV_PITCH + skey] = (bf16)(vreg.x & 0xffff); (Vd)[(soct * 8 + 1) * KV_PITCH + skey] = (bf16)(vreg.x >> 16); (Vd)[(soct * 8 + 2) * KV_PITCH + skey] = (bf16)(vreg.y & 0xffff); (Vd)[(soct * 8 + 3) * KV_PITCH + skey] = (bf16)(vreg.y >> 16); \
+        (Vd)[(soct * 8 + 4) * KV_PITCH + skey] = (bf16)(vreg.z & 0xffff); (Vd)[(soct * 8 + 5) * KV_PITCH + skey] = (bf16)(vreg.z >> 16); (Vd)[(soct * 8 + 6) * KV_PITCH + skey] = (bf16)(vreg.w & 0xffff); (Vd)[(soct * 8 + 7) * KV_PITCH + skey] = (bf16)(vreg.w >> 16); } while (0)
+    if (nb > 0) { const int J = bl[0]; const bf16* src = Zb + (size_t)(J * 64 + skey) * ZP + soct * 8; kreg = *(const v4u*)(src + kcol); vreg = *(const v4u*)(src + vcol);
+        bf16* Ks = (bf16*)(C.lds + A_KV); bf16* Vt = Ks + 64 * KV_PITCH; STAGE_KV(Ks, Vt); }
     __syncthreads();
     for (int i = 0; i < nb; ++i) {
         const int J = bl[i];
         if (i + 1 < nb) { const int Jn = bl[i + 1]; const bf16* src = Zb + (size_t)(Jn * 64 + skey) * ZP + soct * 8; kreg = *(const v4u*)(src + kcol); vreg = *(const v4u*)(src + vcol); }
         const bf16* Ks = (const bf16*)(C.lds + A_KV + (i & 1) * KVBUF_BYTES); const bf16* Vt = Ks + 64 * KV_PITCH;
-        int lo[2], hi[2]; const int rel = qb - J;
-#pragma unroll
-        for (int s = 0; s < 2; ++s) { const int qo = th * 32 + s * 16 + c16;
-            if (type == 0) { lo[s] = (rel == 8) ? qo + 1 : 0; hi[s] = (rel == 0) ? qo : 63; }
-            else { const bool sel = (sm[s] >> J) & 1u; lo[s] = sel ? 0 : 200; hi[s] = sel ? ((rel == 0) ? qo : 63) : -200; }
+        int lo[2], hi[2]; bool selok[2]; const int rel = qb - J;
+#pragma unroll
+        for (int s = 0; s < 2; ++s) { const int qo = th * 32 + s * 16 + c16; const bool sel = (type == 0) || ((sm[s] >> J) & 1u); selok[s] = sel;
+            lo[s] = sel ? ((type == 0 && rel == 8) ? qo + 1 : 0) : 200; hi[s] = sel ? ((rel == 0) ? qo : 63) : -200;
             lo[s] -= 4 * g; hi[s] -= 4 * g; }
-        attn_block(Ks, Vt, qf, O, mrun, lrun, lo, hi, c16, g);
-        if (i + 1 < nb) { bf16* Kn = (bf16*)(C.lds + A_KV + ((i + 1) & 1) * KVBUF_BYTES); bf16* Vn = Kn + 64 * KV_PITCH;
-            *(v4u*)(Kn + skey * KV_PITCH + soct * 8) = kreg;
-            Vn[(soct * 8 + 0) * KV_PITCH + skey] = (bf16)(vreg.x & 0xffff); Vn[(soct * 8 + 1) * KV_PITCH + skey] = (bf16)(vreg.x >> 16); Vn[(soct * 8 + 2) * KV_PITCH + skey] = (bf16)(vreg.y & 0xffff); Vn[(soct * 8 + 3) * KV_PITCH + skey] = (bf16)(vreg.y >> 16);
-            Vn[(soct * 8 + 4) * KV_PITCH + skey] = (bf16)(vreg.z & 0xffff); Vn[(soct * 8 + 5) * KV_PITCH + skey] = (bf16)(vreg.z >> 16); Vn[(soct * 8 + 6) * KV_PITCH + skey] = (bf16)(vreg.w & 0xffff); Vn[(soct * 8 + 7) * KV_PITCH + skey] = (bf16)(vreg.w >> 16); }
+        if (rel == 0 || (type == 0 && rel == 8)) attn_block<2>(Ks, Vt, qf, O, mrun, lpart, lo, hi, selok, c16, g);
+        else if (type == 0) attn_block<0>(Ks, Vt, qf, O, mrun, lpart, lo, hi, selok, c16, g);
+        else attn_block<1>(Ks, Vt, qf, O, mrun, lpart, lo, hi, selok, c16, g);
+        if (i + 1 < nb) { bf16* Kn = (bf16*)(C.lds + A_KV + ((i + 1) & 1) * KVBUF_BYTES); bf16* Vn = Kn + 64 * KV_PITCH; STAGE_KV(Kn, Vn); }
         __syncthreads();
     }
-#pragma unroll
-    for (int s = 0; s < 2; ++s) { const float f = lrun[s] > 0.f ? gate[s] / lrun[s] : 0.f;
+#undef STAGE_KV
+#pragma unroll
+    for (int s = 0; s < 2; ++s) { float l = lpart[s]; l += __shfl_xor(l, 16); l += __shfl_xor(l, 32); const float f = l > 0.f ? gate[s] / l : 0.f;
 #pragma unroll
         for (int dt = 0; dt < 4; ++dt) out[s][dt] = out[s][dt] + O[s][dt] * f; }
 }
@@ -705,7 +723,7 @@
 #pragma unroll
           for (int kt = 0; kt < 8; ++kt)
 #pragma unroll
-              for (int j = 0; j < 4; ++j) { const float v = sc[s][kt][j]; const float p = (v > -1.0e29f) ? exp2f(v - mx) : 0.f; sc[s][kt][j] = p; ps += p; }
+              for (int j = 0; j < 4; ++j) { const float v = sc[s][kt][j]; const float p = (v > -1.0e29f) ? __builtin_amdgcn_exp2f(v - mx) : 0.f; sc[s][kt][j] = p; ps += p; }
           ps += __shfl_xor(ps, 16); ps += __shfl_xor(ps, 32);
           const float inv = ps > 0.f ? 1.0f / ps : 0.f;
 #pragma unroll
@@ -726,7 +744,7 @@
 #pragma unroll
       for (int kk = 0; kk < 4; ++kk) if (2 * kk < nkt) { bf16x8 pf[2];
 #pragma unroll
-          for (int s = 0; s < 2; ++s) { const f32x4 a = sc[s][2 * kk], bq = sc[s][2 * kk + 1]; v4u t; t.x = pk2(a[0], a[1]); t.y = pk2(a[2], a[3]); t.z = pk2(bq[0], bq[1]); t.w = pk2(bq[2], bq[3]); pf[s] = __builtin_bit_cast(bf16x8, t); }
+          for (int s = 0; s < 2; ++s) { const f32x4 a = sc[s][2 * kk], bq = sc[s][2 * kk + 1]; v4u t; t.x = cvtpk(a[0], a[1]); t.y = cvtpk(a[2], a[3]); t.z = cvtpk(bq[0], bq[1]); t.w = cvtpk(bq[2], bq[3]); pf[s] = __builtin_bit_cast(bf16x8, t); }
 #pragma unroll
           for (int dt = 0; dt < 4; ++dt) { const bf16* vp = Vct + (dt * 16 + c16) * VCT_PITCH + (2 * kk) * 16 + g * 4; const v2u v0 = *(const v2u*)vp, v1 = *(const v2u*)(vp + 16);
               v4u t; t.x = v0.x; t.y = v0.y; t.z = v1.x; t.w = v1.y; const bf16x8 vf = __builtin_bit_cast(bf16x8, t);
@@ -770,6 +788,15 @@
     __syncthreads();
 }
 
+#ifndef REP_P2
+#define REP_P2 1
+#endif
+#ifndef REP_P3
+#define REP_P3 1
+#endif
+#ifndef REP_G
+#define REP_G 1
+#endif
 constexpr int N_PHASES = 1 + DEPTH * 8;
 __global__ void __launch_bounds__(NTHR, 2) hybrid_fwd(Args args) {
     extern __shared__ __attribute__((aligned(16))) unsigned char lds[];
@@ -790,11 +817,12 @@
     _Pragma("unroll") for (int l = 0; l < DEPTH; ++l) {
         ph = 1 + l * 8;
 
-        if (IN(ph)) { const Ctx Cp = fresh(C); unsigned char* ws = Cp.ws; pg8::Gemm g{(const pg8::bf16_t*)(ws + WS_XNB), (const pg8::bf16_t*)(ws + WS_WIN) + (size_t)l * ZP * DM, M, ZP, DM}; pg8::StaticOrder S; S.init(M, ZP, Cp.G, Cp.bid);
+        if (IN(ph)) for (int rep_ = 0; rep_ < REP_G; ++rep_) { if (rep_) xcd_barrier(bar); const Ctx Cp = fresh(C); unsigned char* ws = Cp.ws; pg8::Gemm g{(const pg8::bf16_t*)(ws + WS_XNB), (const pg8::bf16_t*)(ws + WS_WIN) + (size_t)l * ZP * DM, M, ZP, DM}; pg8::StaticOrder S; S.init(M, ZP, Cp.G, Cp.bid);
             pg8::EpiBf16<0> E{(pg8::bf16_t*)(ws + WS_Z), ZP};
             pg8::gemm_phase<pg8::EpiBf16<0>, pg8::StaticOrder, true, true>((LAS unsigned char*)lds, g, S, E); }
         SEAM(ph); ++ph;
         if (IN(ph)) {
+            for (int rep_ = 0; rep_ < REP_P2; ++rep_) { if (rep_) xcd_barrier(bar);
             const Ctx Cp = fresh(C);
 #ifndef NO_CONV
             for (int u = Cp.bid; u < 256; u += Cp.G) conv_unit(Cp, ARGS, l, u);
@@ -817,28 +845,29 @@
 
 
 #ifndef NO_ROPE
-            rope_pass(Cp);
-#endif
+            if (rep_ == 0) rope_pass(Cp);
+#endif
+            }
 
         }
         SEAM(ph); ++ph;
 
 #ifndef NO_NSA
-        if (IN(ph)) { const Ctx Cp = fresh(C); for (int u = Cp.G - 1 - Cp.bid; u >= 0 && u < 256; u += Cp.G) nsa_unit(Cp, u); }
+        if (IN(ph)) for (int rep_ = 0; rep_ < REP_P3; ++rep_) { if (rep_) xcd_barrier(bar); const Ctx Cp = fresh(C); for (int u = Cp.G - 1 - Cp.bid; u >= 0 && u < 256; u += Cp.G) nsa_unit(Cp, u); }
 #endif
 
         SEAM(ph); ++ph;
-        if (IN(ph)) { const Ctx Cp = fresh(C); unsigned char* ws = Cp.ws; pg8::Gemm g{(const pg8::bf16_t*)(ws + WS_MIX), (const pg8::bf16_t*)(ws + WS_WOUT) + (size_t)l * DM * DM, M, DM, DM}; pg8::StaticOrder S; S.init(M, DM, Cp.G, Cp.bid);
+        if (IN(ph)) for (int rep_ = 0; rep_ < REP_G; ++rep_) { if (rep_) xcd_barrier(bar); const Ctx Cp = fresh(C); unsigned char* ws = Cp.ws; pg8::Gemm g{(const pg8::bf16_t*)(ws + WS_MIX), (const pg8::bf16_t*)(ws + WS_WOUT) + (size_t)l * DM * DM, M, DM, DM}; pg8::StaticOrder S; S.init(M, DM, Cp.G, Cp.bid);
             pg8::EpiF32 E{(float*)(ws + WS_Y1), DM};
             pg8::gemm_phase<pg8::EpiF32, pg8::StaticOrder, true, true>((LAS unsigned char*)lds, g, S, E); }
         SEAM(ph); ++ph;
         if (IN(ph)) { CA& A = ARGS; const Ctx Cp = fresh(C); norm_phase(Cp, (const float*)(Cp.ws + WS_Y1), (l == 0) ? (const float*)A.in[0] : (const float*)A.out, A.out, (const float*)A.in[3] + l * DM, (const float*)A.in[4] + l * DM, (bf16*)(Cp.ws + WS_XNA)); }
         SEAM(ph); ++ph;
-        if (IN(ph)) { const Ctx Cp = fresh(C); unsigned char* ws = Cp.ws; pg8::Gemm g{(const pg8::bf16_t*)(ws + WS_XNA), (const pg8::bf16_t*)(ws + WS_W1) + (size_t)l * FF * DM, M, FF, DM}; pg8::StaticOrder S; S.init(M, FF, Cp.G, Cp.bid);
+        if (IN(ph)) for (int rep_ = 0; rep_ < REP_G; ++rep_) { if (rep_) xcd_barrier(bar); const Ctx Cp = fresh(C); unsigned char* ws = Cp.ws; pg8::Gemm g{(const pg8::bf16_t*)(ws + WS_XNA), (const pg8::bf16_t*)(ws + WS_W1) + (size_t)l * FF * DM, M, FF, DM}; pg8::StaticOrder S; S.init(M, FF, Cp.G, Cp.bid);
             pg8::EpiBf16<2> E{(pg8::bf16_t*)(ws + WS_F), FF};
             pg8::gemm_phase<pg8::EpiBf16<2>, pg8::StaticOrder, true, true>((LAS unsigned char*)lds, g, S, E); }
         SEAM(ph); ++ph;
-        if (IN(ph)) { const Ctx Cp = fresh(C); unsigned char* ws = Cp.ws; pg8::Gemm g{(const pg8::bf16_t*)(ws + WS_F), (const pg8::bf16_t*)(ws + WS_W2) + (size_t)l * DM * FF, M, DM, FF}; pg8::StaticOrder S; S.init(M, DM, Cp.G, Cp.bid);
+        if (IN(ph)) for (int rep_ = 0; rep_ < REP_G; ++rep_) { if (rep_) xcd_barrier(bar); const Ctx Cp = fresh(C); unsigned char* ws = Cp.ws; pg8::Gemm g{(const pg8::bf16_t*)(ws + WS_F), (const pg8::bf16_t*)(ws + WS_W2) + (size_t)l * DM * FF, M, DM, FF}; pg8::StaticOrder S; S.init(M, DM, Cp.G, Cp.bid);
             pg8::EpiF32 E{(float*)(ws + WS_Y2), DM};
             pg8::gemm_phase<pg8::EpiF32, pg8::StaticOrder, true, true>((LAS unsigned char*)lds, g, S, E); }
         SEAM(ph); ++ph;
```

After: 1.368 ms. 1.11x faster.
